# Kernel optimization log

Measured on AMD Instinct MI355X. Metric: run time of the kernel, lower is better.

## Reference

```python
"""One inference step of a hybrid diffusion / flow-matching trunk (DEPTH layers).

Each layer: adaLN-modulated pre-RMSNorm -> single combined input projection whose
columns are split between two parallel head groups (differential attention with
QK-norm and 2-D axial rotary on latent tokens; short gated depthwise width-3
convolution) -> concat -> one output projection -> gated residual; then an
adaLN-modulated pre-RMSNorm -> SwiGLU MLP with a centred depthwise width-3
convolution between up-projection and activation -> gated residual.
Context tokens use c_ctx for modulation and read only context tokens; latent
tokens use c and attend in one softmax to all latent keys plus all context keys.

Inputs:
  x_prompt (BATCH, SEQ, D_MODEL)         context tokens of group (i)
  x_sample (DEC_BATCH, DEC_SEQ, D_MODEL) noisy latent tokens of group (ii)
  cache_k  (DEC_BATCH, DEPTH, PAST_LEN, N_HEADS, 2, HEAD_DIM) cached context keys (QK-normed, no position)
  cache_v  (DEC_BATCH, DEPTH, PAST_LEN, N_HEADS, V_DIM)       cached context values
  c        (DEC_BATCH, D_MODEL) conditioning vectors, c_ctx (D_MODEL,) context modulation vector
  weights stacked over a leading DEPTH axis.
Returns (y_prompt, y_sample, new_k, new_v):
  y_prompt (BATCH, SEQ, D_MODEL), y_sample (DEC_BATCH, DEC_SEQ, D_MODEL),
  new_k (BATCH, DEPTH, SEQ, N_HEADS, 2, HEAD_DIM), new_v (BATCH, DEPTH, SEQ, N_HEADS, V_DIM).
"""
import math
import jax, jax.numpy as jnp
from jax import lax

D_MODEL = 1024
BATCH = 16
SEQ = 256
DEPTH = 2
DEC_BATCH = 2
DEC_SEQ = 2048
PAST_LEN = 256

GRID_W = 64
D_MIX = D_MODEL
D_ATTN = D_MIX // 2
D_CONV = D_MIX - D_ATTN
N_HEADS = 4
HEAD_DIM = D_ATTN // (2 * N_HEADS)
V_DIM = 2 * HEAD_DIM
CONV_W = 3
D_FF = 2816
ROPE_BASE = 10000.0
EPS = 1e-6
Q_BLOCK = 128
N_MOD = 6
D_IN = 3 * D_ATTN + 3 * D_CONV
SPLITS = (D_ATTN, 2 * D_ATTN, 3 * D_ATTN, 3 * D_ATTN + D_CONV, 3 * D_ATTN + 2 * D_CONV)


def _rmsnorm(x, g):
    xf = x.astype(jnp.float32)
    r = lax.rsqrt(jnp.mean(xf * xf, axis=-1, keepdims=True) + EPS)
    return (xf * r).astype(x.dtype) * g


def _dwconv3(u, w):
    up = jnp.pad(u, ((0, 0), (1, 1), (0, 0)))
    return up[:, :-2] * w[0] + up[:, 1:-1] * w[1] + up[:, 2:] * w[2]


def _grid_angles(n_tok):
    rows = n_tok // GRID_W
    row = jnp.repeat(jnp.arange(rows, dtype=jnp.float32), GRID_W)
    col = jnp.tile(jnp.arange(GRID_W, dtype=jnp.float32), rows)
    n_freq = HEAD_DIM // 4
    inv = ROPE_BASE ** (-jnp.arange(n_freq, dtype=jnp.float32) / n_freq)
    return row[:, None] * inv[None], col[:, None] * inv[None]


def _rot_axis(x, ang):
    half = x.shape[-1] // 2
    cos = jnp.cos(ang)[None, :, None, None, :].astype(x.dtype)
    sin = jnp.sin(ang)[None, :, None, None, :].astype(x.dtype)
    x1, x2 = x[..., :half], x[..., half:]
    return jnp.concatenate([x1 * cos - x2 * sin, x2 * cos + x1 * sin], axis=-1)


def _rope_2d(x, ang_row, ang_col):
    h = HEAD_DIM // 2
    return jnp.concatenate([_rot_axis(x[..., :h], ang_row), _rot_axis(x[..., h:], ang_col)], axis=-1)


def _diff_attention(q, k, v, lam):
    bsz, lq = q.shape[:2]
    nb = lq // Q_BLOCK
    qb = q.reshape(bsz, nb, Q_BLOCK, N_HEADS, 2, HEAD_DIM).transpose(1, 0, 2, 3, 4, 5)
    scale = HEAD_DIM ** -0.5

    def block(qblk):
        s = jnp.einsum('bqhsd,bkhsd->bhsqk', qblk, k).astype(jnp.float32) * scale
        p = jax.nn.softmax(s, axis=-1)
        a = p[:, :, 0] - lam * p[:, :, 1]
        return jnp.einsum('bhqk,bkhe->bqhe', a.astype(v.dtype), v)

    o = lax.map(block, qb)
    return o.transpose(1, 0, 2, 3, 4).reshape(bsz, lq, N_HEADS, V_DIM)


def setup_inputs(seed: int = 0) -> dict:
    key = jax.random.key(seed)
    ks = jax.random.split(key, 24)
    f32 = jnp.float32
    nrm = lambda k, shape, s: jax.random.normal(k, shape, f32) * s
    return {
        'x_prompt': nrm(ks[0], (BATCH, SEQ, D_MODEL), 1.0),
        'x_sample': nrm(ks[1], (DEC_BATCH, DEC_SEQ, D_MODEL), 1.0),
        'cache_k': nrm(ks[2], (DEC_BATCH, DEPTH, PAST_LEN, N_HEADS, 2, HEAD_DIM), 1.0),
        'cache_v': nrm(ks[3], (DEC_BATCH, DEPTH, PAST_LEN, N_HEADS, V_DIM), 1.0),
        'c': nrm(ks[4], (DEC_BATCH, D_MODEL), 1.0),
        'c_ctx': nrm(ks[5], (D_MODEL,), 1.0),
        'w_mod': nrm(ks[6], (DEPTH, D_MODEL, N_MOD * D_MODEL), D_MODEL ** -0.5),
        'b_mod': nrm(ks[7], (DEPTH, N_MOD * D_MODEL), 0.02),
        'norm1_g': 1.0 + nrm(ks[8], (DEPTH, D_MODEL), 0.02),
        'w_in': nrm(ks[9], (DEPTH, D_MODEL, D_IN), D_MODEL ** -0.5),
        'q_norm_g': 1.0 + nrm(ks[10], (DEPTH, HEAD_DIM), 0.02),
        'k_norm_g': 1.0 + nrm(ks[11], (DEPTH, HEAD_DIM), 0.02),
        'lambda_q1': nrm(ks[12], (DEPTH, HEAD_DIM), 0.1),
        'lambda_k1': nrm(ks[13], (DEPTH, HEAD_DIM), 0.1),
        'lambda_q2': nrm(ks[14], (DEPTH, HEAD_DIM), 0.1),
        'lambda_k2': nrm(ks[15], (DEPTH, HEAD_DIM), 0.1),
        'subln_g': 1.0 + nrm(ks[16], (DEPTH, V_DIM), 0.02),
        'conv_w': nrm(ks[17], (DEPTH, CONV_W, D_CONV), CONV_W ** -0.5),
        'conv_norm_g': 1.0 + nrm(ks[18], (DEPTH, D_CONV), 0.02),
        'w_out': nrm(ks[19], (DEPTH, D_MIX, D_MODEL), D_MIX ** -0.5),
        'norm2_g': 1.0 + nrm(ks[20], (DEPTH, D_MODEL), 0.02),
        'w_up': nrm(ks[21], (DEPTH, D_MODEL, 2 * D_FF), D_MODEL ** -0.5),
        'ffn_conv_w': nrm(ks[22], (DEPTH, CONV_W, 2 * D_FF), CONV_W ** -0.5),
        'w_down': nrm(ks[23], (DEPTH, D_FF, D_MODEL), D_FF ** -0.5),
    }


def reference(x_prompt, x_sample, cache_k, cache_v, c, c_ctx, w_mod, b_mod, norm1_g, w_in,
              q_norm_g, k_norm_g, lambda_q1, lambda_k1, lambda_q2, lambda_k2, subln_g,
              conv_w, conv_norm_g, w_out, norm2_g, w_up, ffn_conv_w, w_down):

    def layer(l, x, cvec, ctx_kv, ang):
        m = (jax.nn.silu(cvec) @ w_mod[l] + b_mod[l])[..., None, :]
        sh1, sc1, g1, sh2, sc2, g2 = jnp.split(m, N_MOD, axis=-1)
        h = _rmsnorm(x, norm1_g[l]) * (1 + sc1) + sh1
        bsz, n = x.shape[:2]
        q, k, v, bg, cg, xc = jnp.split(h @ w_in[l], SPLITS, axis=-1)
        q = _rmsnorm(q.reshape(bsz, n, N_HEADS, 2, HEAD_DIM), q_norm_g[l])
        k = _rmsnorm(k.reshape(bsz, n, N_HEADS, 2, HEAD_DIM), k_norm_g[l])
        v = v.reshape(bsz, n, N_HEADS, V_DIM)
        if ang is None:
            k_all, v_all = k, v
        else:
            q = _rope_2d(q, *ang)
            k = _rope_2d(k, *ang)
            k_all = jnp.concatenate([ctx_kv[0], k], axis=1)
            v_all = jnp.concatenate([ctx_kv[1], v], axis=1)
        lam_init = 0.8 - 0.6 * math.exp(-0.3 * l)
        f = lambda a: a.astype(jnp.float32)
        lam = (jnp.exp(jnp.sum(f(lambda_q1[l]) * f(lambda_k1[l])))
               - jnp.exp(jnp.sum(f(lambda_q2[l]) * f(lambda_k2[l]))) + lam_init)
        o = _diff_attention(q, k_all, v_all, lam)
        o = (_rmsnorm(o, subln_g[l]) * (1.0 - lam_init)).reshape(bsz, n, D_ATTN)
        y = _rmsnorm(bg * _dwconv3(cg * xc, conv_w[l]), conv_norm_g[l])
        x = x + g1 * (jnp.concatenate([o, y], axis=-1) @ w_out[l])
        h2 = _rmsnorm(x, norm2_g[l]) * (1 + sc2) + sh2
        a, b = jnp.split(_dwconv3(h2 @ w_up[l], ffn_conv_w[l]), 2, axis=-1)
        x = x + g2 * ((jax.nn.silu(a) * b) @ w_down[l])
        return x, k, v

    xp = x_prompt
    ks_new, vs_new = [], []
    for l in range(DEPTH):
        xp, k_l, v_l = layer(l, xp, c_ctx, None, None)
        ks_new.append(k_l)
        vs_new.append(v_l)
    y_prompt = xp
    new_k = jnp.stack(ks_new, axis=1)
    new_v = jnp.stack(vs_new, axis=1)

    ang = _grid_angles(x_sample.shape[1])
    xs = x_sample
    for l in range(DEPTH):
        xs, _, _ = layer(l, xs, c, (cache_k[:, l], cache_v[:, l]), ang)
    y_sample = xs

    return (y_prompt, y_sample, new_k, new_v)
```

## Files before the change

kernel.hip:

```cpp
#include <hip/hip_runtime.h>
#include <hip/hip_cooperative_groups.h>
#include <cstdio>
#include <cstdint>
#include <math.h>
namespace cg = cooperative_groups;
#define GAS __attribute__((address_space(1)))
#define LAS __attribute__((address_space(3)))
namespace pg8 {
#define PG8_LAS __attribute__((address_space(3)))
typedef unsigned short bf16_t;
typedef short bf16x8 __attribute__((ext_vector_type(8)));
typedef float f32x4 __attribute__((ext_vector_type(4)));
typedef unsigned u32x4 __attribute__((ext_vector_type(4)));
constexpr int BM = 256, BK = 64, HALF = 128, HTB = HALF * BK * 2  , STAGE_BYTES = 8 * HTB, NXCD = 8, WGM = 8;

__host__ __device__ __forceinline__ int lds_byte(int r, int c) { const int st = (r >> 4) * 2 + (c >> 5), rr = r & 15, cc = c & 31, ob = rr * 64 + cc * 2; return st * 1024 + (ob ^ (((ob >> 9) & 1) << 5)); }
__host__ __device__ __forceinline__ void stage_rc(int b, int& R, int& C) { const int st = b / 1024, sb = b % 1024, swz = sb ^ (((sb >> 9) & 1) << 5); R = (st >> 1) * 16 + swz / 64; C = (st & 1) * 32 + (swz % 64) / 2; }
__host__ __device__ __forceinline__ int perm32(int rho) { const int n = rho >> 4, i = rho & 15; return 8 * (i >> 2) + 4 * n + (i & 3); }

struct Unit { int pm, pn; };
struct Gemm { const bf16_t* A; const bf16_t* Bt; int M, N, K; };

struct StaticOrder {
    int nM, nN, nwg, G, c;
    __host__ __device__ void init(int M, int N, int G_, int c_) { nM = M / BM; nN = N / BM; nwg = nM * nN; G = G_; c = c_; }
    __host__ __device__ bool next(int i, Unit& u) const {
        const long L = (long)i * G + c; if (L >= nwg) return false;
        int wgid = (int)L; { const int q = nwg / NXCD, r = nwg % NXCD, xcd = wgid % NXCD, off = wgid / NXCD; wgid = (xcd < r ? xcd * (q + 1) : r * (q + 1) + (xcd - r) * q) + off; }
        const int nig = WGM * nN, gid = wgid / nig, fm = gid * WGM, gsz = (nM - fm) < WGM ? (nM - fm) : WGM;
        u.pm = fm + ((wgid % nig) % gsz); u.pn = (wgid % nig) / gsz; return true;
    }
    __device__ __forceinline__ int arow(int pm) const { return pm * BM; }
    __device__ __forceinline__ void a_ready(const Unit&) const {}
    __device__ __forceinline__ void done(const Unit&) const {}
};
struct OrderUp : StaticOrder {
    __device__ __forceinline__ int arow(int pm) const { return pm < 16 ? pm * BM : 4096 + ((pm - 16) / 9) * 2048 + ((pm - 16) % 9) * 254 - 1; }
};

__device__ __forceinline__ unsigned cvt_pk_bf16(float lo, float hi) { unsigned r; asm volatile("v_cvt_pk_bf16_f32 %0, %1, %2" : "=v"(r) : "v"(lo), "v"(hi)); return r; }
__device__ __forceinline__ u32x4 pair16(f32x4 v0, f32x4 v1) {
    const unsigned ax = cvt_pk_bf16(v0[0], v0[1]), ay = cvt_pk_bf16(v0[2], v0[3]), bx = cvt_pk_bf16(v1[0], v1[1]), by = cvt_pk_bf16(v1[2], v1[3]);
    const auto rx = __builtin_amdgcn_permlane16_swap(ax, bx, false, false); const auto ry = __builtin_amdgcn_permlane16_swap(ay, by, false, false);
    return (u32x4){rx[0], ry[0], rx[1], ry[1]};
}
__device__ __forceinline__ int pair16_col(int fq) { return 16 * (fq & 1) + 8 * (fq >> 1); }
__device__ __forceinline__ void unpair16(u32x4 q, f32x4& v0, f32x4& v1) {
    const auto rx = __builtin_amdgcn_permlane16_swap(q[0], q[2], false, false); const auto ry = __builtin_amdgcn_permlane16_swap(q[1], q[3], false, false);
    v0 = (f32x4){__uint_as_float(rx[0] << 16), __uint_as_float(rx[0] & 0xffff0000u), __uint_as_float(ry[0] << 16), __uint_as_float(ry[0] & 0xffff0000u)};
    v1 = (f32x4){__uint_as_float(rx[1] << 16), __uint_as_float(rx[1] & 0xffff0000u), __uint_as_float(ry[1] << 16), __uint_as_float(ry[1] & 0xffff0000u)};
}
template <int AI, int XIN, int OUT> struct EpiRes {
    static constexpr bool PERM = false, AFTER_DRAIN = false;
    const float* xin0; const float* xin1; bf16_t* xr; float* out; const float* gate;
    bf16_t* xa; const float* gnext; const float* scnext; float* rowss;
    struct Pre { u32x4 q[XIN == 1 ? AI : 1][4][2]; };
    __device__ __forceinline__ void pre(const Unit& u, int wr, int wc, int fr, int fq, Pre& p) const {
        if (XIN == 1) { const int r0 = u.pm * (AI * HALF), colp = u.pn * BM + wc * 32 + pair16_col(fq);
#pragma unroll
            for (int ai = 0; ai < AI; ++ai)
#pragma unroll
                for (int m = 0; m < 4; ++m)
#pragma unroll
                    for (int bj = 0; bj < 2; ++bj) p.q[ai][m][bj] = *(const u32x4*)(xr + (size_t)(r0 + ai * HALF + wr * 64 + m * 16 + fr) * 1024 + colp + bj * HALF); }
    }
    __device__ __forceinline__ void operator()(const f32x4 (&acc)[AI][2][4][2], const Unit& u, int wr, int wc, int fr_, int fq_, const Pre& pre) const {
        int fr = fr_, fq = fq_; asm volatile("" : "+v"(fr), "+v"(fq));
        const int r0 = u.pm * (AI * HALF);
        const float* xb = (r0 < 4096) ? xin0 + (size_t)r0 * 1024 : xin1 + (size_t)(r0 - 4096) * 1024;
        const int grp = (r0 < 4096) ? 0 : 1 + ((r0 - 4096) >> 11);
        const int col0 = u.pn * BM + wc * 32 + 4 * fq, colp = u.pn * BM + wc * 32 + pair16_col(fq);
        f32x4 gv[2][2], gs[2][2];
#pragma unroll
        for (int bj = 0; bj < 2; ++bj)
#pragma unroll
            for (int n = 0; n < 2; ++n) { const int c = col0 + bj * HALF + n * 16; gv[bj][n] = *(const f32x4*)(gate + (size_t)grp * 6144 + c);
                if (xa) gs[bj][n] = *(const f32x4*)(gnext + c) * (*(const f32x4*)(scnext + (size_t)grp * 6144 + c) + 1.f); else gs[bj][n] = gv[bj][n]; }
        f32x4 xin[XIN == 0 ? AI : 1][4][2][2];
        if (XIN == 0) {
#pragma unroll
            for (int ai = 0; ai < AI; ++ai)
#pragma unroll
                for (int m = 0; m < 4; ++m)
#pragma unroll
                    for (int bj = 0; bj < 2; ++bj) { const int rl = ai * HALF + wr * 64 + m * 16 + fr;
                        xin[ai][m][bj][0] = *(const f32x4*)(xb + (size_t)rl * 1024 + col0 + bj * HALF); xin[ai][m][bj][1] = *(const f32x4*)(xb + (size_t)rl * 1024 + col0 + bj * HALF + 16); } }
#pragma unroll
        for (int ai = 0; ai < AI; ++ai)
#pragma unroll
            for (int m = 0; m < 4; ++m) { const int rl = ai * HALF + wr * 64 + m * 16 + fr; float ssq = 0.f;
#pragma unroll
                for (int bj = 0; bj < 2; ++bj) { f32x4 xv[2], o[2], yv[2];
                    if (XIN == 0) { xv[0] = xin[XIN == 0 ? ai : 0][m][bj][0]; xv[1] = xin[XIN == 0 ? ai : 0][m][bj][1]; }
                    else unpair16(pre.q[ai][m][bj], xv[0], xv[1]);
#pragma unroll
                    for (int n = 0; n < 2; ++n) { o[n] = xv[n] + gv[bj][n] * acc[ai][bj][m][n];
                        if (OUT == 0) __builtin_nontemporal_store(o[n], (f32x4*)(out + (size_t)(r0 + rl) * 1024 + col0 + bj * HALF + n * 16));
                        if (xa) { ssq += (o[n][0] * o[n][0] + o[n][1] * o[n][1]) + (o[n][2] * o[n][2] + o[n][3] * o[n][3]); yv[n] = o[n] * gs[bj][n]; } }
                    if (OUT == 1) *(u32x4*)(xr + (size_t)(r0 + rl) * 1024 + colp + bj * HALF) = pair16(o[0], o[1]);
                    if (xa) *(u32x4*)(xa + (size_t)(r0 + rl) * 1024 + colp + bj * HALF) = pair16(yv[0], yv[1]); }
                if (xa) { ssq += __shfl_xor(ssq, 16); ssq += __shfl_xor(ssq, 32); if (fq == 0) atomicAdd(rowss + r0 + rl, ssq); } }
    }
};
typedef _Float16 h2_t __attribute__((ext_vector_type(2)));
template <int CTRL> __device__ __forceinline__ h2_t dpph(h2_t old, h2_t src) {
    return __builtin_bit_cast(h2_t, __builtin_amdgcn_update_dpp(__builtin_bit_cast(int, old), __builtin_bit_cast(int, src), CTRL, 0xf, 0xf, false)); }
__device__ __forceinline__ h2_t pkh(float a, float b) { return __builtin_bit_cast(h2_t, __builtin_amdgcn_cvt_pkrtz(a, b)); }
struct EpiSwiglu {
    static constexpr bool PERM = true, AFTER_DRAIN = false;
    const float* cw; bf16_t* act; PG8_LAS float* edge; const float* rowss; const float* bias;
    __device__ __forceinline__ void operator()(f32x4 (&acc)[2][2][4][2], const Unit& u, int wr, int wc, int fr_, int fq_) const {
        int fr = fr_, fq = fq_; asm volatile("" : "+v"(fr), "+v"(fq));
        int row0, vlo = 0, vhi = 256, olo = 0, ohi = 256;
        if (u.pm < 16) row0 = u.pm * 256;
        else { const int b = (u.pm - 16) / 9, i = (u.pm - 16) % 9, t0 = 254 * i - 1; row0 = 4096 + 2048 * b + t0; vlo = (i == 0) ? 1 : 0; vhi = (2048 - t0) < 256 ? (2048 - t0) : 256; olo = 1; ohi = vhi < 255 ? vhi : 255; }
        h2_t U[2][2][4][2][2];
        {
            const int grp = u.pm < 16 ? 0 : 1 + (u.pm - 16) / 9;
            const bool need_mask = vlo > 0 || vhi < 256;
            f32x4 bv[2][2];
#pragma unroll
            for (int bj = 0; bj < 2; ++bj)
#pragma unroll
                for (int n = 0; n < 2; ++n) bv[bj][n] = *(const f32x4*)(bias + (size_t)grp * 5632 + u.pn * BM + bj * HALF + wc * 32 + 8 * fq + 4 * n);
            if (!need_mask) {
#pragma unroll
                for (int ai = 0; ai < 2; ++ai)
#pragma unroll
                    for (int m = 0; m < 4; ++m) { const float rs = rsqrtf(rowss[row0 + ai * HALF + wr * 64 + m * 16 + fr] * (1.f / 1024.f) + 1e-6f);
#pragma unroll
                        for (int bj = 0; bj < 2; ++bj)
#pragma unroll
                            for (int n = 0; n < 2; ++n) { const f32x4 v = acc[ai][bj][m][n] * rs + bv[bj][n]; U[ai][bj][m][n][0] = pkh(v[0], v[1]); U[ai][bj][m][n][1] = pkh(v[2], v[3]); } }
            } else {
#pragma unroll
                for (int ai = 0; ai < 2; ++ai)
#pragma unroll
                    for (int m = 0; m < 4; ++m) { const int rho = ai * HALF + wr * 64 + m * 16 + fr; const bool ok = rho >= vlo && rho < vhi;
                        const float rs = rsqrtf(rowss[row0 + rho] * (1.f / 1024.f) + 1e-6f);
#pragma unroll
                        for (int bj = 0; bj < 2; ++bj)
#pragma unroll
                            for (int n = 0; n < 2; ++n) { f32x4 v = acc[ai][bj][m][n] * rs + bv[bj][n]; v[0] = ok ? v[0] : 0.f; v[1] = ok ? v[1] : 0.f; v[2] = ok ? v[2] : 0.f; v[3] = ok ? v[3] : 0.f;
                                U[ai][bj][m][n][0] = pkh(v[0], v[1]); U[ai][bj][m][n][1] = pkh(v[2], v[3]); } }
            }
        }
#pragma unroll
        for (int ai = 0; ai < 2; ++ai) { const int seg = ai * 2 + wr;
#pragma unroll
            for (int bj = 0; bj < 2; ++bj)
#pragma unroll
                for (int n = 0; n < 2; ++n) {
                    if (fr == 0)  { PG8_LAS h2_t* p = (PG8_LAS h2_t*)(edge + ((seg * 2 + 0) * 4 + wc) * 64 + (bj * 2 + n) * 16 + fq * 4); p[0] = U[ai][bj][0][n][0]; p[1] = U[ai][bj][0][n][1]; }
                    if (fr == 15) { PG8_LAS h2_t* p = (PG8_LAS h2_t*)(edge + ((seg * 2 + 1) * 4 + wc) * 64 + (bj * 2 + n) * 16 + fq * 4); p[0] = U[ai][bj][3][n][0]; p[1] = U[ai][bj][3][n][1]; } } }
        asm volatile("s_waitcnt lgkmcnt(0)" ::: "memory"); __builtin_amdgcn_s_barrier(); asm volatile("" ::: "memory");
        const int cj = u.pn * HALF + wc * 32 + 8 * fq;
        const h2_t zero2 = {(_Float16)0.f, (_Float16)0.f};
        uint2 keep[2][4];
#pragma unroll
        for (int n = 0; n < 2; ++n) {
            h2_t w[3][2][2];
#pragma unroll
            for (int tp = 0; tp < 3; ++tp)
#pragma unroll
                for (int bj = 0; bj < 2; ++bj) { const f32x4 wf = *(const f32x4*)(cw + tp * 5632 + bj * 2816 + cj + 4 * n); w[tp][bj][0] = pkh(wf[0], wf[1]); w[tp][bj][1] = pkh(wf[2], wf[3]); }
#pragma unroll
            for (int ai = 0; ai < 2; ++ai) { const int seg = ai * 2 + wr;
                h2_t above[2][2], below[2][2];
#pragma unroll
                for (int bj = 0; bj < 2; ++bj)
#pragma unroll
                    for (int p = 0; p < 2; ++p) {
                        above[bj][p] = seg > 0 ? ((const PG8_LAS h2_t*)(edge + (((seg - 1) * 2 + 1) * 4 + wc) * 64 + (bj * 2 + n) * 16 + fq * 4))[p] : zero2;
                        below[bj][p] = seg < 3 ? ((const PG8_LAS h2_t*)(edge + (((seg + 1) * 2 + 0) * 4 + wc) * 64 + (bj * 2 + n) * 16 + fq * 4))[p] : zero2; }
#pragma unroll
                for (int m = 0; m < 4; ++m) { const int rho = ai * HALF + wr * 64 + m * 16 + fr;
                    h2_t c[2][2];
#pragma unroll
                    for (int bj = 0; bj < 2; ++bj)
#pragma unroll
                        for (int p = 0; p < 2; ++p) { const h2_t cur = U[ai][bj][m][n][p];
                            const h2_t oldu = (m > 0) ? dpph<0x121>(U[ai][bj][m > 0 ? m - 1 : 0][n][p], U[ai][bj][m > 0 ? m - 1 : 0][n][p]) : above[bj][p];
                            const h2_t up = dpph<0x111>(oldu, cur);
                            const h2_t oldd = (m < 3) ? dpph<0x12F>(U[ai][bj][m < 3 ? m + 1 : 3][n][p], U[ai][bj][m < 3 ? m + 1 : 3][n][p]) : below[bj][p];
                            const h2_t dn = dpph<0x101>(oldd, cur);
                            c[bj][p] = w[1][bj][p] * cur + w[0][bj][p] * up + w[2][bj][p] * dn; }
                    float r[4];
#pragma unroll
                    for (int e = 0; e < 4; ++e) { const float x = (float)c[0][e >> 1][e & 1], y = (float)c[1][e >> 1][e & 1];
                        r[e] = x * __builtin_amdgcn_rcpf(1.f + __builtin_amdgcn_exp2f(-1.4426950408889634f * x)) * y; }
                    uint2 o; o.x = cvt_pk_bf16(r[0], r[1]); o.y = cvt_pk_bf16(r[2], r[3]);
                    if (n == 0) keep[ai][m] = o;
                    else { u32x4 q; q.x = keep[ai][m].x; q.y = keep[ai][m].y; q.z = o.x; q.w = o.y;
                        if (rho >= olo && rho < ohi) *(u32x4*)(act + (size_t)(row0 + rho) * 2816 + cj) = q; } }
            }
        }
    }
};
template <class Epi, class Sched, bool ALIGN_EPI = false, bool SP2 = false>
__device__ __forceinline__ void gemm_phase(PG8_LAS unsigned char* lds, const Gemm g, const Sched& S, const Epi& E) {
    int tid_ = threadIdx.x; asm volatile("" : "+v"(tid_));
    const int tid = tid_, wid = __builtin_amdgcn_readfirstlane(tid >> 6), lane = tid & 63, wr = wid >> 2, wc = wid & 3, fr = lane & 15, fq = lane >> 4;
    const int K = g.K, nt = K / BK;
    unsigned voffA[2], voffB[2];
#pragma unroll
    for (int i = 0; i < 2; ++i) { int R, C; stage_rc(tid * 16 + i * 8192, R, C); const int Rb = Epi::PERM ? ((R & ~31) + perm32(R & 31)) : R;
        voffA[i] = (unsigned)(R * K + C) * 2u; voffB[i] = (unsigned)(Rb * K + C) * 2u; }
    const size_t kstep = (size_t)(BK * 2);
    const size_t hstep = (size_t)HALF * K * 2;
    const size_t tstep = 2 * hstep;
    const unsigned ldsw = (unsigned)wid * 1024u;
    const int aoff = lds_byte(wr * 64 + fr, fq * 8), boff = lds_byte(wc * 32 + fr, fq * 8);
#define PG8_SA(b, h) (((b) * 2 + (h)) * HTB)
#define PG8_SB(b, h) ((4 + (b) * 2 + (h)) * HTB)
#define PG8_STAGE(bufoff, gbase, voff) do { _Pragma("unroll") for (int _i = 0; _i < 2; ++_i) \
        __builtin_amdgcn_global_load_lds((const unsigned*)((const char*)(gbase) + (voff)[_i]), (PG8_LAS unsigned*)(lds + (bufoff) + ldsw + _i * 8192), 16, 0, 0); } while (0)
#define PG8_LDA(dst, b, h) do { _Pragma("unroll") for (int m = 0; m < 4; ++m) _Pragma("unroll") for (int k = 0; k < 2; ++k) dst[m][k] = *(const PG8_LAS bf16x8*)(lds + PG8_SA(b, h) + aoff + m * 2048 + k * 1024); } while (0)
#define PG8_LDB(dst, b, h) do { _Pragma("unroll") for (int n = 0; n < 2; ++n) _Pragma("unroll") for (int k = 0; k < 2; ++k) dst[n][k] = *(const PG8_LAS bf16x8*)(lds + PG8_SB(b, h) + boff + n * 2048 + k * 1024); } while (0)
#define PG8_MMA(ai, bj, At, Bt) do { __builtin_amdgcn_s_setprio(1); _Pragma("unroll") for (int m = 0; m < 4; ++m) _Pragma("unroll") for (int n = 0; n < 2; ++n) _Pragma("unroll") for (int k = 0; k < 2; ++k) \
        acc[ai][bj][m][n] = __builtin_amdgcn_mfma_f32_16x16x32_bf16(Bt[n][k], At[m][k], acc[ai][bj][m][n], 0, 0, 0); __builtin_amdgcn_s_setprio(0); } while (0)
#define PG8_WAIT_V(n) asm volatile("s_waitcnt vmcnt(" #n ")" ::: "memory")
#define PG8_WAIT_L(n) asm volatile("s_waitcnt lgkmcnt(" #n ")" ::: "memory")
#define PG8_BAR __builtin_amdgcn_s_barrier()
#define PG8_SCHED __builtin_amdgcn_sched_barrier(0)
    Unit cur, nxt; int ui = 0;
    if (!S.next(0, cur)) return;
    f32x4 acc[2][2][4][2];
#pragma unroll
    for (int a = 0; a < 2; ++a)
#pragma unroll
        for (int b = 0; b < 2; ++b)
#pragma unroll
            for (int m = 0; m < 4; ++m)
#pragma unroll
                for (int n = 0; n < 2; ++n) acc[a][b][m][n] = (f32x4){0.f, 0.f, 0.f, 0.f};
    bf16x8 At[4][2], B0[2][2], B1[2][2];
    const char* cA = (const char*)g.A + (size_t)S.arow(cur.pm) * (size_t)K * 2; const char* cB = (const char*)g.Bt + (size_t)cur.pn * tstep;
    S.a_ready(cur);
    if constexpr (SP2) {
        PG8_STAGE(PG8_SB(0, 0), cB, voffB); PG8_STAGE(PG8_SB(0, 1), cB + hstep, voffB); PG8_STAGE(PG8_SA(0, 0), cA, voffA); PG8_STAGE(PG8_SA(0, 1), cA + hstep, voffA);
        if (wr == 1) PG8_BAR;
        PG8_WAIT_V(2); PG8_BAR;
        PG8_STAGE(PG8_SB(1, 0), cB + kstep, voffB); PG8_STAGE(PG8_SA(1, 0), cA + kstep, voffA); PG8_STAGE(PG8_SB(1, 1), cB + hstep + kstep, voffB);
        PG8_WAIT_V(6); PG8_BAR;
    } else {
        PG8_STAGE(PG8_SB(0, 0), cB, voffB); PG8_STAGE(PG8_SA(0, 0), cA, voffA); PG8_STAGE(PG8_SB(0, 1), cB + hstep, voffB); PG8_STAGE(PG8_SA(0, 1), cA + hstep, voffA);
        if (wr == 1) PG8_BAR;
        PG8_WAIT_V(4); PG8_BAR;
        PG8_STAGE(PG8_SB(1, 0), cB + kstep, voffB); PG8_STAGE(PG8_SA(1, 0), cA + kstep, voffA); PG8_STAGE(PG8_SB(1, 1), cB + hstep + kstep, voffB);
        PG8_WAIT_V(6); PG8_BAR;
    }
    for (;;) {
        const bool has_next = S.next(ui + 1, nxt);
        const char* nA = has_next ? (const char*)g.A + (size_t)S.arow(nxt.pm) * (size_t)K * 2 : cA; const char* nB = has_next ? (const char*)g.Bt + (size_t)nxt.pn * tstep : cB;
        for (int t = 0; t < nt; t += 2) {
            const bool last = (t == nt - 2);
            const char* a1 = cA + (size_t)(t + 1) * kstep;
            const char* a2 = last ? nA : cA + (size_t)(t + 2) * kstep; const char* b2 = last ? nB : cB + (size_t)(t + 2) * kstep;
            const char* a3 = a2 + kstep; const char* b3 = b2 + kstep;
            if (last && has_next) S.a_ready(nxt);
            if constexpr (SP2) {
            PG8_LDB(B0, 0, 0); PG8_LDB(B1, 0, 1); PG8_SCHED; PG8_LDA(At, 0, 0); PG8_STAGE(PG8_SA(1, 1), a1 + hstep, voffA);
            PG8_WAIT_V(8); PG8_WAIT_L(0); PG8_BAR; PG8_MMA(0, 0, At, B0); PG8_MMA(0, 1, At, B1); PG8_BAR; PG8_SCHED;
            PG8_LDA(At, 0, 1); PG8_STAGE(PG8_SB(0, 0), b2, voffB); PG8_STAGE(PG8_SB(0, 1), b2 + hstep, voffB); PG8_STAGE(PG8_SA(0, 0), a2, voffA);
            PG8_WAIT_V(8); PG8_WAIT_L(0); PG8_BAR; PG8_MMA(1, 0, At, B0); PG8_MMA(1, 1, At, B1); PG8_BAR; PG8_SCHED;
            PG8_LDB(B0, 1, 0); PG8_LDB(B1, 1, 1); PG8_SCHED; PG8_LDA(At, 1, 0); PG8_STAGE(PG8_SA(0, 1), a2 + hstep, voffA);
            PG8_WAIT_V(8); PG8_WAIT_L(0); PG8_BAR; PG8_MMA(0, 0, At, B0); PG8_MMA(0, 1, At, B1); PG8_BAR; PG8_SCHED;
            PG8_LDA(At, 1, 1); PG8_STAGE(PG8_SB(1, 0), b3, voffB); PG8_STAGE(PG8_SB(1, 1), b3 + hstep, voffB); PG8_STAGE(PG8_SA(1, 0), a3, voffA);
            PG8_WAIT_V(8); PG8_WAIT_L(0); PG8_BAR; PG8_MMA(1, 0, At, B0); PG8_MMA(1, 1, At, B1); PG8_BAR; PG8_SCHED;
            } else {
            PG8_LDB(B0, 0, 0); PG8_SCHED; PG8_LDA(At, 0, 0); PG8_STAGE(PG8_SA(1, 1), a1 + hstep, voffA);
            PG8_WAIT_L(8); PG8_BAR; PG8_WAIT_L(0); PG8_MMA(0, 0, At, B0); PG8_BAR; PG8_SCHED;
            PG8_LDB(B1, 0, 1); PG8_STAGE(PG8_SB(0, 0), b2, voffB);
            PG8_BAR; PG8_WAIT_L(0); PG8_MMA(0, 1, At, B1); PG8_BAR;
            PG8_LDA(At, 0, 1); PG8_STAGE(PG8_SA(0, 0), a2, voffA);
            PG8_BAR; PG8_WAIT_L(0); PG8_MMA(1, 0, At, B0); PG8_BAR; PG8_SCHED;
            PG8_STAGE(PG8_SB(0, 1), b2 + hstep, voffB);
            PG8_WAIT_V(6); PG8_BAR; PG8_MMA(1, 1, At, B1); PG8_BAR;
            PG8_LDB(B0, 1, 0); PG8_SCHED; PG8_LDA(At, 1, 0); PG8_STAGE(PG8_SA(0, 1), a2 + hstep, voffA);
            PG8_WAIT_L(8); PG8_BAR; PG8_WAIT_L(0); PG8_MMA(0, 0, At, B0); PG8_BAR; PG8_SCHED;
            PG8_LDB(B1, 1, 1); PG8_STAGE(PG8_SB(1, 0), b3, voffB);
            PG8_BAR; PG8_WAIT_L(0); PG8_MMA(0, 1, At, B1); PG8_BAR;
            PG8_LDA(At, 1, 1); PG8_STAGE(PG8_SA(1, 0), a3, voffA);
            PG8_BAR; PG8_WAIT_L(0); PG8_MMA(1, 0, At, B0); PG8_BAR; PG8_SCHED;
            PG8_STAGE(PG8_SB(1, 1), b3 + hstep, voffB);
            PG8_WAIT_V(6); PG8_BAR; PG8_MMA(1, 1, At, B1); PG8_BAR;
            }
        }
        if constexpr (ALIGN_EPI) { if (wr == 0) PG8_BAR; }
        if constexpr (!Epi::AFTER_DRAIN) { E(acc, cur, wr, wc, fr, fq); S.done(cur); }
        if (!has_next) break;
#pragma unroll
        for (int a = 0; a < 2; ++a)
#pragma unroll
            for (int b = 0; b < 2; ++b)
#pragma unroll
                for (int m = 0; m < 4; ++m)
#pragma unroll
                    for (int n = 0; n < 2; ++n) acc[a][b][m][n] = (f32x4){0.f, 0.f, 0.f, 0.f};
        cur = nxt; cA = nA; cB = nB; ++ui;
        if constexpr (ALIGN_EPI) { if (wr == 1) PG8_BAR; }
    }
    PG8_WAIT_V(0);
    if constexpr (!ALIGN_EPI) { if (wr == 0) PG8_BAR; }
    PG8_BAR;
    if constexpr (Epi::AFTER_DRAIN) { E.fused(acc, cur, wr, wc, fr, fq, lds, wid, lane); S.done(cur); }
#undef PG8_SA
#undef PG8_SB
#undef PG8_STAGE
#undef PG8_LDA
#undef PG8_LDB
#undef PG8_MMA
#undef PG8_WAIT_V
#undef PG8_WAIT_L
#undef PG8_BAR
#undef PG8_SCHED
}
struct HalfOrder {
    int nM, nN, nwg, G, c;
    __host__ __device__ void init(int M, int N, int G_, int c_) { nM = M / HALF; nN = N / BM; nwg = nM * nN; G = G_; c = c_; }
    __host__ __device__ bool next(int i, Unit& u) const {
        const long L = (long)i * G + c; if (L >= nwg) return false;
        int wgid = (int)L; { const int q = nwg / NXCD, r = nwg % NXCD, xcd = wgid % NXCD, off = wgid / NXCD; wgid = (xcd < r ? xcd * (q + 1) : r * (q + 1) + (xcd - r) * q) + off; }
        const int nig = WGM * nN, gid = wgid / nig, fm = gid * WGM, gsz = (nM - fm) < WGM ? (nM - fm) : WGM;
        u.pm = fm + ((wgid % nig) % gsz); u.pn = (wgid % nig) / gsz; return true;
    }
    __device__ __forceinline__ int arow(int pm) const { return pm * HALF; }
};
struct HalfOrderMix : HalfOrder {
    __host__ __device__ bool next(int i, Unit& u) const { if (!HalfOrder::next(i, u)) return false; u.pm = (u.pm + 32 * i) % nM; return true; }
};
constexpr int PH_STG = 3 * HTB;
template <class Epi, class Sched, bool MMA_FIRST>
__device__ __forceinline__ void gemm_phase_h_impl(PG8_LAS unsigned char* lds, const Gemm g, const Sched& S, const Epi& E) {
    int tid_ = threadIdx.x; asm volatile("" : "+v"(tid_));
    const int tid = tid_, wid = __builtin_amdgcn_readfirstlane(tid >> 6), lane = tid & 63, wr = wid >> 2, wc = wid & 3, fr = lane & 15, fq = lane >> 4;
    const int K = g.K, nt = K / BK;
    unsigned voffA[2], voffB[2];
#pragma unroll
    for (int i = 0; i < 2; ++i) { int R, C; stage_rc(tid * 16 + i * 8192, R, C); const int Rb = Epi::PERM ? ((R & ~31) + perm32(R & 31)) : R;
        voffA[i] = (unsigned)(R * K + C) * 2u; voffB[i] = (unsigned)(Rb * K + C) * 2u; }
    const size_t kstep = (size_t)(BK * 2), hstep = (size_t)HALF * K * 2, tstepB = 2 * hstep;
    const unsigned ldsw = (unsigned)wid * 1024u;
    const int aoff = lds_byte(wr * 64 + fr, fq * 8), boff = lds_byte(wc * 32 + fr, fq * 8);
#define PH_STAGE(bufoff, gbase, voff) do { _Pragma("unroll") for (int _i = 0; _i < 2; ++_i) \
        __builtin_amdgcn_global_load_lds((const unsigned*)((const char*)(gbase) + (voff)[_i]), (PG8_LAS unsigned*)(lds + (bufoff) + ldsw + _i * 8192), 16, 0, 0); } while (0)
#define PH_STAGE3(so, ga, gb) do { PH_STAGE((so), ga, voffA); PH_STAGE((so) + HTB, gb, voffB); PH_STAGE((so) + 2 * HTB, (gb) + hstep, voffB); } while (0)
#define PH_LDALL(so, At, B0, B1) do { \
        _Pragma("unroll") for (int n = 0; n < 2; ++n) _Pragma("unroll") for (int k = 0; k < 2; ++k) B0[n][k] = *(const PG8_LAS bf16x8*)(lds + (so) + HTB + boff + n * 2048 + k * 1024); \
        _Pragma("unroll") for (int n = 0; n < 2; ++n) _Pragma("unroll") for (int k = 0; k < 2; ++k) B1[n][k] = *(const PG8_LAS bf16x8*)(lds + (so) + 2 * HTB + boff + n * 2048 + k * 1024); \
        _Pragma("unroll") for (int m = 0; m < 4; ++m) _Pragma("unroll") for (int k = 0; k < 2; ++k) At[m][k] = *(const PG8_LAS bf16x8*)(lds + (so) + aoff + m * 2048 + k * 1024); } while (0)
#define PH_MMA(bj, At, Bt) do { _Pragma("unroll") for (int m = 0; m < 4; ++m) _Pragma("unroll") for (int n = 0; n < 2; ++n) _Pragma("unroll") for (int k = 0; k < 2; ++k) \
        acc[0][bj][m][n] = __builtin_amdgcn_mfma_f32_16x16x32_bf16(Bt[n][k], At[m][k], acc[0][bj][m][n], 0, 0, 0); } while (0)
#define PH_SYNC6() do { __builtin_amdgcn_s_waitcnt(0x0076); asm volatile("" ::: "memory"); __builtin_amdgcn_s_barrier(); __builtin_amdgcn_sched_barrier(0); } while (0)
#define PH_SYNC0() do { __builtin_amdgcn_s_waitcnt(0x0070); asm volatile("" ::: "memory"); __builtin_amdgcn_s_barrier(); __builtin_amdgcn_sched_barrier(0); } while (0)
    Unit cur, nxt; int ui = 0;
    if (!S.next(0, cur)) return;
    f32x4 acc[1][2][4][2];
#pragma unroll
    for (int b = 0; b < 2; ++b)
#pragma unroll
        for (int m = 0; m < 4; ++m)
#pragma unroll
            for (int n = 0; n < 2; ++n) acc[0][b][m][n] = (f32x4){0.f, 0.f, 0.f, 0.f};
    bf16x8 Xa[4][2], Xb0[2][2], Xb1[2][2], Ya[4][2], Yb0[2][2], Yb1[2][2];
    const char* cA = (const char*)g.A + (size_t)S.arow(cur.pm) * (size_t)K * 2; const char* cB = (const char*)g.Bt + (size_t)cur.pn * tstepB;
    typename Epi::Pre pre; E.pre(cur, wr, wc, fr, fq, pre);
    int s0 = 0, s1 = PH_STG, s2 = 2 * PH_STG;
    PH_STAGE3(s0, cA, cB); PH_STAGE3(s1, cA + kstep, cB + kstep); PH_STAGE3(s2, cA + 2 * kstep, cB + 2 * kstep);
    PH_SYNC6();
    PH_LDALL(s0, Xa, Xb0, Xb1);
    __builtin_amdgcn_s_waitcnt(0xC07F);
    for (;;) {
        const bool has_next = S.next(ui + 1, nxt);
        const char* nA = has_next ? (const char*)g.A + (size_t)S.arow(nxt.pm) * (size_t)K * 2 : cA; const char* nB = has_next ? (const char*)g.Bt + (size_t)nxt.pn * tstepB : cB;
        for (int t = 0; t < nt; t += 2) {
            const int t3 = t + 3, t4 = t + 4;
            const char* a3 = t3 < nt ? cA + (size_t)t3 * kstep : nA + (size_t)(t3 - nt) * kstep; const char* b3 = t3 < nt ? cB + (size_t)t3 * kstep : nB + (size_t)(t3 - nt) * kstep;
            const char* a4 = t4 < nt ? cA + (size_t)t4 * kstep : nA + (size_t)(t4 - nt) * kstep; const char* b4 = t4 < nt ? cB + (size_t)t4 * kstep : nB + (size_t)(t4 - nt) * kstep;
            if constexpr (!MMA_FIRST) {
                PH_SYNC6();
                PH_STAGE3(s0, a3, b3);
                PH_LDALL(s1, Ya, Yb0, Yb1);
                __builtin_amdgcn_sched_barrier(0);
                __builtin_amdgcn_s_setprio(1); PH_MMA(0, Xa, Xb0); PH_MMA(1, Xa, Xb1); __builtin_amdgcn_s_setprio(0);
                PH_SYNC6();
                PH_STAGE3(s1, a4, b4);
                PH_LDALL(s2, Xa, Xb0, Xb1);
                __builtin_amdgcn_sched_barrier(0);
                __builtin_amdgcn_s_setprio(1); PH_MMA(0, Ya, Yb0); PH_MMA(1, Ya, Yb1); __builtin_amdgcn_s_setprio(0);
            } else {
                PH_SYNC6();
                __builtin_amdgcn_s_setprio(1); PH_MMA(0, Xa, Xb0); __builtin_amdgcn_s_setprio(0);
                __builtin_amdgcn_sched_barrier(0);
                PH_STAGE3(s0, a3, b3);
                PH_LDALL(s1, Ya, Yb0, Yb1);
                __builtin_amdgcn_sched_barrier(0);
                __builtin_amdgcn_s_setprio(1); PH_MMA(1, Xa, Xb1); __builtin_amdgcn_s_setprio(0);
                PH_SYNC6();
                __builtin_amdgcn_s_setprio(1); PH_MMA(0, Ya, Yb0); __builtin_amdgcn_s_setprio(0);
                __builtin_amdgcn_sched_barrier(0);
                PH_STAGE3(s1, a4, b4);
                PH_LDALL(s2, Xa, Xb0, Xb1);
                __builtin_amdgcn_sched_barrier(0);
                __builtin_amdgcn_s_setprio(1); PH_MMA(1, Ya, Yb1); __builtin_amdgcn_s_setprio(0);
            }
            { const int o0 = s0, o1 = s1; s0 = s2; s1 = o0; s2 = o1; }
        }
        E(acc, cur, wr, wc, fr, fq, pre);
        if (!has_next) break;
#pragma unroll
        for (int b = 0; b < 2; ++b)
#pragma unroll
            for (int m = 0; m < 4; ++m)
#pragma unroll
                for (int n = 0; n < 2; ++n) acc[0][b][m][n] = (f32x4){0.f, 0.f, 0.f, 0.f};
        cur = nxt; cA = nA; cB = nB; ++ui;
        E.pre(cur, wr, wc, fr, fq, pre);
    }
    PH_SYNC0();
#undef PH_STAGE
#undef PH_STAGE3
#undef PH_LDALL
#undef PH_MMA
#undef PH_SYNC6
#undef PH_SYNC0
}
template <class Epi, class Sched>
__device__ __forceinline__ void gemm_phase_h(PG8_LAS unsigned char* lds, const Gemm g, const Sched& S, const Epi& E) {
    if (__builtin_amdgcn_readfirstlane(threadIdx.x >> 8) == 0) gemm_phase_h_impl<Epi, Sched, false>(lds, g, S, E);
    else gemm_phase_h_impl<Epi, Sched, true>(lds, g, S, E);
}
}
#define XB_TMO      128
#define XB_XCNT(j)  (256  + 64 * (j))
#define XB_XSUB(j)  (1280 + 64 * (j))
#define XB_XGEN(j)  (2304 + 64 * (j))
#define XB_TOP      3328
#define XB_TOPGEN   3392
#define XCD_BAR_WORDS 3456
#define XB_SPIN_CAP (1u << 18)

__device__ __forceinline__ unsigned xb_ld(unsigned* p)              { return __hip_atomic_load(p, __ATOMIC_RELAXED, __HIP_MEMORY_SCOPE_AGENT); }
__device__ __forceinline__ unsigned xb_add(unsigned* p, unsigned v) { return __hip_atomic_fetch_add(p, v, __ATOMIC_RELAXED, __HIP_MEMORY_SCOPE_AGENT); }
__device__ __forceinline__ unsigned xb_xcc_id() { return (unsigned)__builtin_amdgcn_s_getreg((3 << 11) | 20) & 0xFu; }
#define XB_SPIN(cond, bar) do { unsigned _sp = 0; while (cond) { __builtin_amdgcn_s_sleep(1); \
    if ((++_sp & 255u) == 0u) { if (xb_ld(&(bar)[XB_TMO])) break; if (_sp > XB_SPIN_CAP) { atomicAdd(&(bar)[XB_TMO], 1u); break; } } } } while (0)

struct XcdBarrier {
    unsigned* bar; unsigned x;
    volatile LAS unsigned* st;
};

__device__ __forceinline__ XcdBarrier xcd_barrier_post(unsigned* bar, volatile LAS unsigned* st) {
    XcdBarrier b; b.bar = bar; b.x = xb_xcc_id(); b.st = st;
    if (threadIdx.x == 0) (void)xb_add(&bar[XB_XCNT(b.x)], 1u);
    return b;
}
__device__ __forceinline__ void xcd_barrier_complete(unsigned* bar, unsigned x, unsigned& nloc, unsigned& nx) {
    const unsigned G = gridDim.x * gridDim.y * gridDim.z;
    unsigned sum, cnt, mine, sp = 0u;
    for (;;) {
        sum = 0u; cnt = 0u; mine = 0u;
#pragma unroll
        for (unsigned j = 0; j < 16; ++j) { const unsigned c = xb_ld(&bar[XB_XCNT(j)]); sum += c; cnt += (c > 0u) ? 1u : 0u; mine = (j == x) ? c : mine; }
        if (sum == G) break;
        __builtin_amdgcn_s_sleep(1);
        if ((++sp & 255u) == 0u) { if (xb_ld(&bar[XB_TMO])) break; if (sp > XB_SPIN_CAP) { atomicAdd(&bar[XB_TMO], 1u); break; } }
    }
    nloc = mine > 0u ? mine : 1u; nx = cnt > 0u ? cnt : 1u;
}

__device__ __forceinline__ void xcd_barrier(const XcdBarrier& b) {
    asm volatile("s_waitcnt vmcnt(0)" ::: "memory");
    __syncthreads();
    if (threadIdx.x == 0) {
        unsigned* bar = b.bar;
        __builtin_amdgcn_s_waitcnt(0);
        unsigned nloc = b.st[0], nx = b.st[1];
        if (nloc == 0u) { xcd_barrier_complete(bar, b.x, nloc, nx); b.st[0] = nloc; b.st[1] = nx; }
        const unsigned old = xb_add(&bar[XB_XSUB(b.x)], 1u);
        const unsigned gen = old / nloc;
        if (old + 1u == (gen + 1u) * nloc) {
            __builtin_amdgcn_fence(__ATOMIC_RELEASE, "agent");
            asm volatile("s_waitcnt vmcnt(0)" ::: "memory");
            const unsigned og = xb_add(&bar[XB_TOP], 1u);
            const unsigned tg = og / nx;
            if (og + 1u == (tg + 1u) * nx) xb_add(&bar[XB_TOPGEN], 1u);
            else XB_SPIN(xb_ld(&bar[XB_TOPGEN]) == tg, bar);
            __builtin_amdgcn_fence(__ATOMIC_ACQUIRE, "agent");
            xb_add(&bar[XB_XGEN(b.x)], 1u);
            asm volatile("s_waitcnt vmcnt(0)" ::: "memory");
        } else {
            XB_SPIN(xb_ld(&bar[XB_XGEN(b.x)]) == gen, bar);
            __builtin_amdgcn_fence(__ATOMIC_ACQUIRE, "agent");
            asm volatile("s_waitcnt vmcnt(0)" ::: "memory");
        }
    }
    __syncthreads();
}
typedef unsigned short bf16_t;
typedef unsigned v4u __attribute__((ext_vector_type(4)));
typedef float f32x4 __attribute__((ext_vector_type(4)));
constexpr int D = 1024, NTOK = 8192, NCTX = 4096, DIN = 3072, DFF = 2816, DUP = 5632, NMOD = 6144;
constexpr float EPS = 1e-6f;
constexpr size_t MiB = 1u << 20;
constexpr size_t WS_BAR = 0, BAR_BYTES = 65536;
constexpr size_t WS_LAM = 64 * 1024, WS_ROPE = 72 * 1024, WS_KMAX = 80 * 1024, WS_MOD = 128 * 1024, WS_BIAS1 = 320 * 1024, WS_BIAS2 = 400 * 1024, WS_ROWSS = 576 * 1024;
constexpr int RS_STRIDE = 8704;
constexpr size_t WS_WIN = 1 * MiB, WS_WOUT = 13 * MiB, WS_WUP = 17 * MiB, WS_WDN = 39 * MiB;
constexpr size_t WS_XA = 50 * MiB, WS_ACT = 68 * MiB, WS_U = 112 * MiB;
constexpr size_t WS_BG = 112 * MiB, WS_P = 120 * MiB, WS_Q = 160 * MiB, WS_K = 168 * MiB, WS_V = 177 * MiB, WS_A2 = 186 * MiB;
constexpr size_t WS_XR = 202 * MiB;
constexpr size_t OUT_NK = 8388608, OUT_NV = 12582912;
constexpr int RING_BYTES = 147456, MISC_OFF = RING_BYTES, EDGE_OFF = RING_BYTES + 1024, LDS_BYTES = 159744;
constexpr int NWAVES = 8;

__device__ __forceinline__ float bf2f(bf16_t v) { return __uint_as_float(((unsigned)v) << 16); }
__device__ __forceinline__ unsigned f2bf(float f) { unsigned u = __float_as_uint(f); return (u + 0x7fffu + ((u >> 16) & 1u)) >> 16; }
__device__ __forceinline__ unsigned pk2(float lo, float hi) { return f2bf(lo) | (f2bf(hi) << 16); }
__device__ __forceinline__ int grp_of(int r) { return r < NCTX ? 0 : 1 + ((r - NCTX) >> 11); }
__device__ __forceinline__ int krow_of(int r) { return r < NCTX ? r : NCTX + ((r - NCTX) >> 11) * 2304 + 256 + ((r - NCTX) & 2047); }
__device__ __forceinline__ float silu_f(float x) { return x / (1.f + expf(-x)); }
__device__ __forceinline__ float wave_sum(float v) {
#pragma unroll
    for (int o = 1; o < 64; o <<= 1) v += __shfl_xor(v, o);
    return v;
}
__device__ __forceinline__ float wave_max(float v) {
#pragma unroll
    for (int o = 1; o < 64; o <<= 1) v = fmaxf(v, __shfl_xor(v, o));
    return v;
}
#define LDS_WAIT() asm volatile("s_waitcnt lgkmcnt(0)" ::: "memory")

struct Args { const float* in[24]; float* out; unsigned char* ws; };
struct KA {
    __device__ __forceinline__ const float* operator[](int i) const { const __attribute__((address_space(4))) unsigned char* k = (const __attribute__((address_space(4))) unsigned char*)__builtin_amdgcn_kernarg_segment_ptr(); asm volatile("" : "+s"(k)); return ((const float* const __attribute__((address_space(4)))*)k)[i]; }
};
struct AV {
    KA in;
    __device__ __forceinline__ float* out_() const { return (float*)in[24]; }
    __device__ __forceinline__ unsigned char* ws_() const { return (unsigned char*)in[25]; }
};

__device__ __forceinline__ void p0_transpose_load(f32x4 (&wv)[8], const float* W, int N, int item, int lane) {
    const int nblk = N / 32, kb = item / nblk, nb = item % nblk, k0 = 64 * kb, n0 = 32 * nb;
#pragma unroll
    for (int i = 0; i < 8; ++i) wv[i] = __builtin_nontemporal_load((const f32x4*)&W[(size_t)(k0 + i * 8 + (lane >> 3)) * N + n0 + (lane & 7) * 4]);
}
template <int MAP> __device__ __forceinline__ void p0_transpose_item(const f32x4 (&wv)[8], int K, int N, bf16_t* WT, LAS float* scr, int item, int lane) {
    const int nblk = N / 32, kb = item / nblk, nb = item % nblk, k0 = 64 * kb, n0 = 32 * nb;
#pragma unroll
    for (int i = 0; i < 8; ++i) { LAS float* d = scr + (i * 8 + (lane >> 3)) * 33 + (lane & 7) * 4; d[0] = wv[i][0]; d[1] = wv[i][1]; d[2] = wv[i][2]; d[3] = wv[i][3]; }
    LDS_WAIT(); asm volatile("" ::: "memory");
    const int c = lane & 7;
#pragma unroll
    for (int j = 0; j < 4; ++j) { const int n = (lane >> 3) + 8 * j; const LAS float* s = scr + (8 * c) * 33 + n;
        v4u o; o.x = pk2(s[0 * 33], s[1 * 33]); o.y = pk2(s[2 * 33], s[3 * 33]); o.z = pk2(s[4 * 33], s[5 * 33]); o.w = pk2(s[6 * 33], s[7 * 33]);
        int prow = n0 + n; if (MAP == 1) { const int bj = prow / DFF, j = prow - bj * DFF; prow = (j >> 7) * 256 + bj * 128 + (j & 127); }
        if (MAP == 2) { if (prow < 1024) { const int w = prow & 255, d = w & 63; prow = (prow & ~255) + (d >> 5) * 128 + (w >> 6) * 32 + (d & 31); }
                        else if (prow >= 2048) { const int x = prow >= 2560, j = prow - (x ? 2560 : 2048); prow = (8 + (j >> 7)) * 256 + x * 128 + (j & 127); } }
        *(v4u*)(WT + (size_t)prow * K + k0 + 8 * c) = o; }
    LDS_WAIT(); asm volatile("" ::: "memory");
}

__device__ __forceinline__ void kmax_update(unsigned* p, float v) { atomicMax(p, __float_as_uint(v)); }
namespace pg8 {
template <int AI> struct EpiInProj {
    static constexpr bool PERM = false, AFTER_DRAIN = false;
    struct Pre {}; __device__ __forceinline__ void pre(const Unit&, int, int, int, int, Pre&) const {}
    int l; const float* qg; const float* kg; const float* rope; bf16_t* Q; bf16_t* K; bf16_t* V; bf16_t* BG; bf16_t* P; float* out; unsigned* kmax; const float* rowss; const float* bias;
    __device__ __forceinline__ void operator()(f32x4 (&acc)[AI][2][4][2], const Unit& u, int wr, int wc, int fr_, int fq_, const Pre&) const {
        int fr = fr_, fq = fq_; asm volatile("" : "+v"(fr), "+v"(fq));
        const int r0 = u.pm * (AI * HALF), pn = u.pn; const bool ctx = r0 < 4096;
        const int seqb = ctx ? 0 : (r0 - 4096) >> 11;
        { f32x4 bv[2][2];
#pragma unroll
          for (int bj = 0; bj < 2; ++bj)
#pragma unroll
              for (int n = 0; n < 2; ++n) bv[bj][n] = *(const f32x4*)(bias + (size_t)(ctx ? 0 : 1 + seqb) * 3072 + pn * BM + bj * HALF + wc * 32 + n * 16 + 4 * fq);
#pragma unroll
          for (int ai = 0; ai < AI; ++ai)
#pragma unroll
              for (int m = 0; m < 4; ++m) { const float rs = rsqrtf(rowss[r0 + ai * HALF + wr * 64 + m * 16 + fr] * (1.f / 1024.f) + EPS);
#pragma unroll
                  for (int bj = 0; bj < 2; ++bj)
#pragma unroll
                      for (int n = 0; n < 2; ++n) acc[ai][bj][m][n] = acc[ai][bj][m][n] * rs + bv[bj][n]; } }
        if (pn < 4) {
            const bool isk = pn >= 2; const float* gw = isk ? kg : qg;
            f32x4 g[2][2];
#pragma unroll
            for (int bj = 0; bj < 2; ++bj)
#pragma unroll
                for (int n = 0; n < 2; ++n) g[bj][n] = *(const f32x4*)(gw + 32 * bj + 16 * n + 4 * fq);
            const int cb = 256 * (pn & 1) + 64 * wc + 4 * fq;
            float kmx = 0.f;
            f32x4 rcs[AI][4][2][2];
            if (!ctx) {
#pragma unroll
                for (int ai = 0; ai < AI; ++ai)
#pragma unroll
                    for (int m = 0; m < 4; ++m) { const int t = (r0 + ai * HALF + wr * 64 + m * 16 + fr - 4096) & 2047;
#pragma unroll
                        for (int bj = 0; bj < 2; ++bj) { const int pos = bj ? (t & 63) : (t >> 6);
                            rcs[ai][m][bj][0] = *(const f32x4*)(rope + (pos * 16 + 4 * fq) * 2); rcs[ai][m][bj][1] = *(const f32x4*)(rope + (pos * 16 + 4 * fq) * 2 + 4); } } }
#pragma unroll
            for (int ai = 0; ai < AI; ++ai)
#pragma unroll
                for (int m = 0; m < 4; ++m) { const int row = r0 + ai * HALF + wr * 64 + m * 16 + fr;
                    float ss = 0.f;
#pragma unroll
                    for (int bj = 0; bj < 2; ++bj)
#pragma unroll
                        for (int n = 0; n < 2; ++n) { const f32x4 z = acc[ai][bj][m][n]; ss += (z[0] * z[0] + z[1] * z[1]) + (z[2] * z[2] + z[3] * z[3]); }
                    ss += __shfl_xor(ss, 16); ss += __shfl_xor(ss, 32);
                    const float rs = rsqrtf(ss * (1.f / 64.f) + EPS);
                    f32x4 v[2][2]; float kss = 0.f;
#pragma unroll
                    for (int bj = 0; bj < 2; ++bj)
#pragma unroll
                        for (int n = 0; n < 2; ++n) { v[bj][n] = acc[ai][bj][m][n] * rs * g[bj][n]; const f32x4 q = v[bj][n]; kss += (q[0] * q[0] + q[1] * q[1]) + (q[2] * q[2] + q[3] * q[3]); }
                    if (isk) { kss += __shfl_xor(kss, 16); kss += __shfl_xor(kss, 32); kmx = fmaxf(kmx, kss);
                        if (ctx) { float* nk = out + OUT_NK + ((size_t)((row >> 8) * 2 + l) * 256 + (row & 255)) * 512 + cb;
#pragma unroll
                            for (int bj = 0; bj < 2; ++bj)
#pragma unroll
                                for (int n = 0; n < 2; ++n) __builtin_nontemporal_store(v[bj][n], (f32x4*)(nk + 32 * bj + 16 * n)); } }
                    if (!ctx) {
#pragma unroll
                        for (int bj = 0; bj < 2; ++bj) {
                            const f32x4 cs0 = rcs[ai][m][bj][0], cs1 = rcs[ai][m][bj][1];
                            const float c[4] = {cs0[0], cs0[2], cs1[0], cs1[2]}, s[4] = {cs0[1], cs0[3], cs1[1], cs1[3]};
                            const f32x4 x1 = v[bj][0], x2 = v[bj][1];
#pragma unroll
                            for (int e = 0; e < 4; ++e) { v[bj][0][e] = x1[e] * c[e] - x2[e] * s[e]; v[bj][1][e] = x2[e] * c[e] + x1[e] * s[e]; } } }
                    const int krow = ctx ? row : 4096 + seqb * 2304 + 256 + ((row - 4096) & 2047);
                    bf16_t* dst = (isk ? K + (size_t)krow * 512 : Q + (size_t)row * 512) + cb;
#pragma unroll
                    for (int bj = 0; bj < 2; ++bj) { const u32x4 w = pair16(v[bj][0], v[bj][1]); *(u32x4*)(dst - 4 * fq + 32 * bj + pair16_col(fq)) = w; }
                }
            if (isk) {
                kmx = fmaxf(kmx, __shfl_xor(kmx, 1)); kmx = fmaxf(kmx, __shfl_xor(kmx, 2)); kmx = fmaxf(kmx, __shfl_xor(kmx, 4)); kmx = fmaxf(kmx, __shfl_xor(kmx, 8));
                if (fr == 0 && fq == 0) kmax_update(kmax + l * 256 + (ctx ? (r0 >> 8) : 16 + seqb) * 8 + 4 * (pn & 1) + wc, kmx);
            }
        } else if (pn < 8) {
            const bool isv = pn < 6; const int cb = 256 * (pn & 1) + wc * 32 + 4 * fq;
#pragma unroll
            for (int ai = 0; ai < AI; ++ai)
#pragma unroll
                for (int m = 0; m < 4; ++m) { const int row = r0 + ai * HALF + wr * 64 + m * 16 + fr;
                    const int krow = ctx ? row : 4096 + seqb * 2304 + 256 + ((row - 4096) & 2047);
                    bf16_t* dst = (isv ? V + (size_t)krow * 512 : BG + (size_t)row * 512) + cb;
                    float* nv = out + OUT_NV + ((size_t)((row >> 8) * 2 + l) * 256 + (row & 255)) * 512 + cb;
#pragma unroll
                    for (int bj = 0; bj < 2; ++bj) { const u32x4 w = pair16(acc[ai][bj][m][0], acc[ai][bj][m][1]); *(u32x4*)(dst - 4 * fq + 128 * bj + pair16_col(fq)) = w;
#pragma unroll
                        for (int n = 0; n < 2; ++n) if (isv && ctx) __builtin_nontemporal_store(acc[ai][bj][m][n], (f32x4*)(nv + 128 * bj + 16 * n)); } }
        } else {
            const int cb = 128 * (pn - 8) + wc * 32 + 4 * fq;
#pragma unroll
            for (int ai = 0; ai < AI; ++ai)
#pragma unroll
                for (int m = 0; m < 4; ++m) { const int row = r0 + ai * HALF + wr * 64 + m * 16 + fr;
                    { const u32x4 w = pair16(acc[ai][0][m][0] * acc[ai][1][m][0], acc[ai][0][m][1] * acc[ai][1][m][1]); *(u32x4*)(P + (size_t)row * 512 + cb - 4 * fq + pair16_col(fq)) = w; } }
        }
    }
};
}
__device__ __forceinline__ void phase_prologue(const AV a, LAS unsigned char* lds, int tid, int lane, int wave, int vcu, int G) {
    unsigned char* ws = a.ws_();
    const int bx = blockIdx.x;
    for (int it = bx; it < 256; it += G) {
        LAS float* sc = (LAS float*)lds;
        LAS float* red = (LAS float*)(lds + 12288);
        __syncthreads();
        for (int i = tid; i < 1024; i += 512) { sc[i] = silu_f(a.in[5][i]); sc[1024 + i] = silu_f(a.in[4][i]); sc[2048 + i] = silu_f(a.in[4][1024 + i]); }
        __syncthreads();
        const int l = it >> 7, n0 = (it & 127) * 48, ln = lane < 48 ? lane : 47;
        const float* wp = a.in[6] + (size_t)l * D * NMOD + (size_t)(wave * 128) * NMOD + n0 + ln;
        float a0 = 0.f, a1 = 0.f, a2 = 0.f;
#pragma unroll 32
        for (int k = 0; k < 128; ++k) { const float wv = __builtin_nontemporal_load(&wp[(size_t)k * NMOD]); const int kk = wave * 128 + k; a0 += sc[kk] * wv; a1 += sc[1024 + kk] * wv; a2 += sc[2048 + kk] * wv; }
        red[(wave * 3 + 0) * 64 + lane] = a0; red[(wave * 3 + 1) * 64 + lane] = a1; red[(wave * 3 + 2) * 64 + lane] = a2;
        __syncthreads();
        if (wave < 3 && lane < 48) {
            float s = 0.f;
#pragma unroll
            for (int w = 0; w < 8; ++w) s += red[(w * 3 + wave) * 64 + lane];
            ((float*)(ws + WS_MOD))[((size_t)l * 3 + wave) * NMOD + n0 + lane] = s + a.in[7][l * NMOD + n0 + lane];
        }
        __syncthreads();
    }
    if (bx == G - 1) {
        if (tid < 2) {
            const int l = tid; float s1 = 0.f, s2 = 0.f;
            for (int i = 0; i < 64; ++i) { s1 += a.in[12][l * 64 + i] * a.in[13][l * 64 + i]; s2 += a.in[14][l * 64 + i] * a.in[15][l * 64 + i]; }
            const float lam_init = 0.8f - 0.6f * expf(-0.3f * (float)l);
            float* lam = (float*)(ws + WS_LAM);
            lam[l * 2 + 0] = expf(s1) - expf(s2) + lam_init; lam[l * 2 + 1] = lam_init;
        }
        for (int i = tid; i < 512; i += 512) ((unsigned*)(ws + WS_KMAX))[i] = 0u;
        float* rope = (float*)(ws + WS_ROPE);
        for (int i = tid; i < 64 * 16; i += 512) {
            const int pos = i >> 4, f = i & 15;
            const float ang = (float)pos * powf(10000.f, -(float)f / 16.f);
            rope[i * 2 + 0] = cosf(ang); rope[i * 2 + 1] = sinf(ang);
        }
    }
    for (int i = bx * 512 + tid; i < 4 * RS_STRIDE; i += G * 512) ((float*)(ws + WS_ROWSS))[i] = 0.f;
    LAS float* scr = (LAS float*)(lds + wave * 16384);
    const int gw = vcu * NWAVES + wave, NGW = G * NWAVES;
    constexpr int I_IN = (D / 64) * (DIN / 32), I_OUT = (D / 64) * (D / 32), I_UP = (D / 64) * (DUP / 32), I_DN = (DFF / 64) * (D / 32), I_L = I_IN + I_OUT + I_UP + I_DN;
    auto fetch = [&](f32x4 (&wv)[8], int it) {
        const int l = it / I_L; int r = it % I_L;
        if (r < I_IN) { p0_transpose_load(wv, a.in[9] + (size_t)l * D * DIN, DIN, r, lane); return; } r -= I_IN;
        if (r < I_OUT) { p0_transpose_load(wv, a.in[19] + (size_t)l * D * D, D, r, lane); return; } r -= I_OUT;
        if (r < I_UP) { p0_transpose_load(wv, a.in[21] + (size_t)l * D * DUP, DUP, r, lane); return; } r -= I_UP;
        p0_transpose_load(wv, a.in[23] + (size_t)l * DFF * D, D, r, lane);
    };
    f32x4 nx[8];
    if (gw < 2 * I_L) fetch(nx, gw);
    for (int it = gw; it < 2 * I_L; it += NGW) {
        f32x4 cu[8];
#pragma unroll
        for (int i = 0; i < 8; ++i) cu[i] = nx[i];
        if (it + NGW < 2 * I_L) fetch(nx, it + NGW);
        const int l = it / I_L; int r = it % I_L;
        if (r < I_IN) { p0_transpose_item<2>(cu, D, DIN, (bf16_t*)(ws + WS_WIN) + (size_t)l * DIN * D, scr, r, lane); continue; } r -= I_IN;
        if (r < I_OUT) { p0_transpose_item<0>(cu, D, D, (bf16_t*)(ws + WS_WOUT) + (size_t)l * D * D, scr, r, lane); continue; } r -= I_OUT;
        if (r < I_UP) { p0_transpose_item<1>(cu, D, DUP, (bf16_t*)(ws + WS_WUP) + (size_t)l * DUP * D, scr, r, lane); continue; } r -= I_UP;
        p0_transpose_item<0>(cu, DFF, D, (bf16_t*)(ws + WS_WDN) + (size_t)l * D * DFF, scr, r, lane);
    }
}

__device__ __forceinline__ void phase_prep(const AV a, int lane, int gw, int NGW) {
    unsigned char* ws = a.ws_();
    constexpr int CH = 9, NCI = (DIN + CH - 1) / CH, NCU = (DUP + CH - 1) / CH, NCL = NCI + NCU;
    for (int c = gw; c < 2 * NCL; c += NGW) {
        const int l = c / NCL; int cc = c - l * NCL;
        const bool up = cc >= NCI; if (up) cc -= NCI;
        const int nrows = up ? DUP : DIN, q0 = cc * CH;
        const bf16_t* wt = (up ? (const bf16_t*)(ws + WS_WUP) + (size_t)l * DUP * D : (const bf16_t*)(ws + WS_WIN) + (size_t)l * DIN * D) + lane * 16;
        const float* sh = (const float*)(ws + WS_MOD) + (size_t)l * 3 * NMOD + (up ? 3 * D : 0) + lane * 16;
        v4u w[CH][2];
#pragma unroll
        for (int i = 0; i < CH; ++i) { const int q = q0 + i < nrows ? q0 + i : nrows - 1; w[i][0] = *(const v4u*)(wt + (size_t)q * D); w[i][1] = *(const v4u*)(wt + (size_t)q * D + 8); }
        f32x4 t[3][4];
#pragma unroll
        for (int g = 0; g < 3; ++g)
#pragma unroll
            for (int j = 0; j < 4; ++j) t[g][j] = *(const f32x4*)(sh + (size_t)g * NMOD + 4 * j);
        float* dst = (up ? (float*)(ws + WS_BIAS2) + (size_t)l * 3 * DUP : (float*)(ws + WS_BIAS1) + (size_t)l * 3 * DIN) + (size_t)(lane < 3 ? lane : 0) * nrows;
#pragma unroll
        for (int i = 0; i < CH; ++i) {
            float wv[16];
#pragma unroll
            for (int j = 0; j < 4; ++j) { wv[2 * j] = __uint_as_float(w[i][0][j] << 16); wv[2 * j + 1] = __uint_as_float(w[i][0][j] & 0xffff0000u); wv[8 + 2 * j] = __uint_as_float(w[i][1][j] << 16); wv[8 + 2 * j + 1] = __uint_as_float(w[i][1][j] & 0xffff0000u); }
            float s3[3];
#pragma unroll
            for (int g = 0; g < 3; ++g) { float acc = 0.f;
#pragma unroll
                for (int j = 0; j < 4; ++j) acc += t[g][j][0] * wv[4 * j] + t[g][j][1] * wv[4 * j + 1] + t[g][j][2] * wv[4 * j + 2] + t[g][j][3] * wv[4 * j + 3];
                s3[g] = wave_sum(acc); }
            if (lane < 3 && q0 + i < nrows) dst[q0 + i] = lane == 0 ? s3[0] : (lane == 1 ? s3[1] : s3[2]);
        }
    }
    const float* g1 = a.in[8];
    f32x4 gn[4];
#pragma unroll
    for (int j = 0; j < 4; ++j) gn[j] = *(const f32x4*)(g1 + 4 * lane + 256 * j);
    for (int rb = gw; rb < NTOK; rb += 4 * NGW) {
        f32x4 v[4][4], mul[4][4];
#pragma unroll
        for (int i = 0; i < 4; ++i) { const int r = rb + i * NGW < NTOK ? rb + i * NGW : rb;
            const float* x = r < NCTX ? a.in[0] + (size_t)r * D : a.in[1] + (size_t)(r - NCTX) * D;
            const float* sc = (const float*)(ws + WS_MOD) + (size_t)grp_of(r) * NMOD + D;
#pragma unroll
            for (int j = 0; j < 4; ++j) { v[i][j] = __builtin_nontemporal_load((const f32x4*)(x + 4 * lane + 256 * j)); mul[i][j] = *(const f32x4*)(sc + 4 * lane + 256 * j); } }
#pragma unroll
        for (int i = 0; i < 4; ++i)
#pragma unroll
            for (int j = 0; j < 4; ++j) { asm volatile("" : "+v"(v[i][j]), "+v"(mul[i][j])); }
#pragma unroll
        for (int i = 0; i < 4; ++i) { const int r = rb + i * NGW;
            if (r < NTOK) {
                float ss = 0.f;
#pragma unroll
                for (int j = 0; j < 4; ++j) ss += (v[i][j].x * v[i][j].x + v[i][j].y * v[i][j].y) + (v[i][j].z * v[i][j].z + v[i][j].w * v[i][j].w);
                ss = wave_sum(ss);
                if (lane == 0) ((float*)(ws + WS_ROWSS))[r] = ss;
                bf16_t* o = (bf16_t*)(ws + WS_XA) + (size_t)r * D;
#pragma unroll
                for (int j = 0; j < 4; ++j) { const int c = 4 * lane + 256 * j;
                    const f32x4 y = v[i][j] * gn[j] * (mul[i][j] + 1.f);
                    uint2 w2; w2.x = pk2(y.x, y.y); w2.y = pk2(y.z, y.w); *(uint2*)(o + c) = w2; } } }
    }
}

__device__ __forceinline__ void step_cache_rows(const AV a, int l, int lane, int gw, int NGW) {
    unsigned char* ws = a.ws_();
    for (int i = gw; i < 512; i += NGW) {
        const int b = i >> 8, pos = i & 255;
        const float* ck = a.in[2] + ((size_t)(b * 2 + l) * 256 + pos) * 512 + lane * 8;
        const float* cv = a.in[3] + ((size_t)(b * 2 + l) * 256 + pos) * 512 + lane * 8;
        const f32x4 k0 = __builtin_nontemporal_load((const f32x4*)ck), k1 = __builtin_nontemporal_load((const f32x4*)(ck + 4)), v0 = __builtin_nontemporal_load((const f32x4*)cv), v1 = __builtin_nontemporal_load((const f32x4*)(cv + 4));
        v4u kw, vw; kw.x = pk2(k0.x, k0.y); kw.y = pk2(k0.z, k0.w); kw.z = pk2(k1.x, k1.y); kw.w = pk2(k1.z, k1.w);
        vw.x = pk2(v0.x, v0.y); vw.y = pk2(v0.z, v0.w); vw.z = pk2(v1.x, v1.y); vw.w = pk2(v1.z, v1.w);
        float kss = (k0.x * k0.x + k0.y * k0.y) + (k0.z * k0.z + k0.w * k0.w) + (k1.x * k1.x + k1.y * k1.y) + (k1.z * k1.z + k1.w * k1.w);
        kss += __shfl_xor(kss, 1); kss += __shfl_xor(kss, 2); kss += __shfl_xor(kss, 4);
        if ((lane & 7) == 0) kmax_update((unsigned*)(ws + WS_KMAX) + l * 256 + (16 + b) * 8 + (lane >> 3), kss);
        *(v4u*)((bf16_t*)(ws + WS_K) + (size_t)(NCTX + b * 2304 + pos) * 512 + lane * 8) = kw;
        *(v4u*)((bf16_t*)(ws + WS_V) + (size_t)(NCTX + b * 2304 + pos) * 512 + lane * 8) = vw;
    }
}
__device__ __forceinline__ void convbr_rows(const AV a, int l, int rbase, int lane, int wave) {
    unsigned char* ws = a.ws_();
    const float* cw = a.in[17] + l * 3 * 512 + lane * 8;
    const float* gn = a.in[18] + l * 512 + lane * 8;
    v4u pc[2], pu[2], pd[2], bg[2];
    const v4u z4 = {0u, 0u, 0u, 0u};
#pragma unroll
    for (int k = 0; k < 2; ++k) { const int r = rbase + 2 * wave + k;
        const bool lat = r >= NCTX; const int t = lat ? ((r - NCTX) & 2047) : (r & 255), len = lat ? 2048 : 256;
        const bf16_t* P = (const bf16_t*)(ws + WS_P) + (size_t)r * 512 + lane * 8;
        pc[k] = *(const v4u*)P; pu[k] = (t > 0) ? *(const v4u*)(P - 512) : z4; pd[k] = (t < len - 1) ? *(const v4u*)(P + 512) : z4;
        bg[k] = *(const v4u*)((const bf16_t*)(ws + WS_BG) + (size_t)r * 512 + lane * 8); }
    float w0[8], w1[8], w2[8], g[8];
#pragma unroll
    for (int j = 0; j < 8; ++j) { w0[j] = cw[j]; w1[j] = cw[512 + j]; w2[j] = cw[1024 + j]; g[j] = gn[j]; }
#pragma unroll
    for (int k = 0; k < 2; ++k) { const int r = rbase + 2 * wave + k;
        float y[8]; float ss = 0.f;
#pragma unroll
        for (int j = 0; j < 8; ++j) {
            const float c = __uint_as_float((j & 1) ? (pc[k][j >> 1] & 0xffff0000u) : (pc[k][j >> 1] << 16)), u = __uint_as_float((j & 1) ? (pu[k][j >> 1] & 0xffff0000u) : (pu[k][j >> 1] << 16));
            const float d = __uint_as_float((j & 1) ? (pd[k][j >> 1] & 0xffff0000u) : (pd[k][j >> 1] << 16)), b = __uint_as_float((j & 1) ? (bg[k][j >> 1] & 0xffff0000u) : (bg[k][j >> 1] << 16));
            y[j] = b * (w0[j] * u + w1[j] * c + w2[j] * d); ss += y[j] * y[j]; }
        ss = wave_sum(ss);
        const float rs = rsqrtf(ss * (1.f / 512.f) + EPS);
        v4u o; o.x = pk2(y[0] * rs * g[0], y[1] * rs * g[1]); o.y = pk2(y[2] * rs * g[2], y[3] * rs * g[3]); o.z = pk2(y[4] * rs * g[4], y[5] * rs * g[5]); o.w = pk2(y[6] * rs * g[6], y[7] * rs * g[7]);
        *(v4u*)((bf16_t*)(ws + WS_A2) + (size_t)r * D + 512 + lane * 8) = o; }
}

namespace att {
using bf16x8 = __attribute__((ext_vector_type(8))) short;
using s16x4  = __attribute__((ext_vector_type(4))) short;
using f32x16 = __attribute__((ext_vector_type(16))) float;
using u32x4  = __attribute__((ext_vector_type(4))) unsigned;
#define KSWZ(row, colB) ((row) * 256 + ((colB) ^ (((row) & 7) << 4)))
#define SBAR() __builtin_amdgcn_sched_barrier(0)
__device__ __forceinline__ int crow(int r, int hi) { return (r & 3) + 8 * (r >> 2) + 4 * hi; }
__device__ __forceinline__ unsigned cvtpk(float lo, float hi) { unsigned r; asm volatile("v_cvt_pk_bf16_f32 %0, %1, %2" : "=v"(r) : "v"(lo), "v"(hi)); return r; }
__device__ __forceinline__ int v_st(int k, int c) { const int kk = (k & ~0xC) | ((k & 4) << 1) | ((k & 8) >> 1); return ((kk >> 3) * 4 + (c >> 5)) * 512 + ((kk & 7) * 32 + (c & 31)) * 2; }
__device__ __forceinline__ int v_rd_base(int lane) { return ((lane & 3) << 3) | (((lane >> 2) & 3) << 6) | (((lane >> 4) & 1) << 5) | (((lane >> 5) & 1) << 8); }
constexpr int v_rd_off(int d0, int ks, int half) { return d0 * 512 + ks * 4096 + half * 2048; }
template <int OFF> __device__ __forceinline__ s16x4 tr_read(int vb) {
    s16x4 r; asm volatile("ds_read_b64_tr_b16 %0, %1 offset:%2" : "=&v"(r) : "v"(vb), "i"(OFF) : "memory"); return r;
}
template <int D0> __device__ __forceinline__ void pv_one(f32x16& od, int vb, bf16x8 pa0, bf16x8 pa1, bf16x8 pa2, bf16x8 pa3) {
    const s16x4 l0 = tr_read<v_rd_off(D0, 0, 0)>(vb), h0 = tr_read<v_rd_off(D0, 0, 1)>(vb), l1 = tr_read<v_rd_off(D0, 1, 0)>(vb), h1 = tr_read<v_rd_off(D0, 1, 1)>(vb);
    const s16x4 l2 = tr_read<v_rd_off(D0, 2, 0)>(vb), h2 = tr_read<v_rd_off(D0, 2, 1)>(vb), l3 = tr_read<v_rd_off(D0, 3, 0)>(vb), h3 = tr_read<v_rd_off(D0, 3, 1)>(vb);
    asm volatile("s_waitcnt lgkmcnt(0)" ::: "memory"); SBAR();
#define PK(L, H) (bf16x8){L[0], L[1], L[2], L[3], H[0], H[1], H[2], H[3]}
    od = __builtin_amdgcn_mfma_f32_32x32x16_bf16(pa0, PK(l0, h0), od, 0, 0, 0);
    od = __builtin_amdgcn_mfma_f32_32x32x16_bf16(pa1, PK(l1, h1), od, 0, 0, 0);
    od = __builtin_amdgcn_mfma_f32_32x32x16_bf16(pa2, PK(l2, h2), od, 0, 0, 0);
    od = __builtin_amdgcn_mfma_f32_32x32x16_bf16(pa3, PK(l3, h3), od, 0, 0, 0);
#undef PK
}
constexpr int LDS_STAGE = 65536, LDS_V = 0, LDS_K = 32768, LDS_P1 = 0, LDS_OT = 65536, LDS_WS = 98304;
constexpr float SC_C = 0.125f * 1.4426950408889634f;

__device__ __forceinline__ void attn_unit(const bf16_t* __restrict__ Qb, const bf16_t* __restrict__ Kh, const bf16_t* __restrict__ Vh, int nk, float kmax2_0, float kmax2_1,
                                          float lam, float lam_init, const float* __restrict__ subg, bf16_t* __restrict__ A2o, LAS unsigned char* lds, const AV a, int layer, int conv_rbase) {
    int tid_ = threadIdx.x; asm volatile("" : "+v"(tid_));
    const int tid = tid_, wave = __builtin_amdgcn_readfirstlane(tid >> 6), lane = tid & 63, r32 = lane & 31, hi = lane >> 5;
    const int qg = wave & 1, s = (wave >> 1) & 1, kh = wave >> 2;
    LAS float* li_l = (LAS float*)(lds + LDS_WS + wave * 256);
    LAS float* lpart = (LAS float*)(lds + LDS_WS + 2048);
    LAS float* OT = (LAS float*)(lds + LDS_OT);
    LAS float* P1 = (LAS float*)(lds + LDS_P1);
    bf16x8 qr[4];
    const bf16_t* Qw = Qb + (size_t)(qg * 32 + r32) * 512 + s * 64 + hi * 8;
    float qss = 0.f;
#pragma unroll
    for (int d0 = 0; d0 < 4; ++d0) { qr[d0] = *(const bf16x8*)(Qw + d0 * 16);
#pragma unroll
        for (int j = 0; j < 8; ++j) { const float q = __uint_as_float(((unsigned)(unsigned short)qr[d0][j]) << 16); qss += q * q; } }
    qss += __shfl_xor(qss, 32);
    const float mC = -(sqrtf(qss * (s ? kmax2_1 : kmax2_0)) * 1.01f) * SC_C;
    const int vb0 = (int)(unsigned)(size_t)(lds + LDS_V) + v_rd_base(lane) + kh * 16384;
    unsigned soff[8];
#pragma unroll
    for (int i = 0; i < 8; ++i) { const int q = (wave & 1) * 8 + i;
        if (wave < 4) { const int sub = 2 * q + (lane >> 5), kk = (sub >> 2) * 8 + ((lane & 31) >> 2), c = (sub & 3) * 32 + (lane & 3) * 8;
                        const int k = (kk & ~0xC) | ((kk & 4) << 1) | ((kk & 8) >> 1); soff[i] = (unsigned)(k * 1024 + c * 2); }
        else          { const int row = q * 4 + (lane >> 4), ch = (lane & 15) ^ (row & 15); soff[i] = (unsigned)(row * 1024 + ch * 16); } }
    const char* gsrc = (const char*)(wave < 4 ? Vh : Kh) + (size_t)(((wave >> 1) & 1) * 64) * 1024;
    const int ldst = (wave >> 1) * 16384 + (wave & 1) * 8192;
#define STAGE(b, key0) do { const char* g_ = gsrc + (size_t)(key0) * 1024; _Pragma("unroll") for (int i = 0; i < 8; ++i) \
        __builtin_amdgcn_global_load_lds((const unsigned*)(g_ + soff[i]), (LAS unsigned*)(lds + (b) * LDS_STAGE + ldst + i * 1024), 16, 0, 0); } while (0)
#define LBARV() do { asm volatile("s_waitcnt vmcnt(0) lgkmcnt(0)" ::: "memory"); __builtin_amdgcn_s_barrier(); asm volatile("" ::: "memory"); } while (0)
    f32x16 o0 = {}, o1 = {}, o2 = {}, o3 = {}; float l = 0.f;
    const int NS = nk >> 7;
    STAGE(0, 0);
    convbr_rows(a, layer, conv_rbase, lane, wave);
    LBARV();
    const int ldsb = (int)(unsigned)(size_t)lds;
    int kad0, kad1, kad2, kad3;
    { const int sw = (r32 & 15) << 4, rb = ldsb + LDS_K + kh * 16384 + r32 * 256, cs = s * 128 + hi * 16;
      kad0 = rb + ((cs + 0 * 32) ^ sw); kad1 = rb + ((cs + 1 * 32) ^ sw); kad2 = rb + ((cs + 2 * 32) ^ sw); kad3 = rb + ((cs + 3 * 32) ^ sw); }
#define KRD(dst, addr, OFF) asm volatile("ds_read_b128 %0, %1 offset:%2" : "=&v"(dst) : "v"(addr), "i"(OFF) : "memory")
#define LWAIT(N) do { asm volatile("s_waitcnt lgkmcnt(%0)" :: "n"(N) : "memory"); SBAR(); } while (0)
#define EXPP(P, r) do { P[r] = __builtin_amdgcn_exp2f(fmaf(P[r], SC_C, mC)); ps += P[r]; } while (0)
#define VGRP(D0, H, G) do { G##a = tr_read<v_rd_off(D0, 2 * (H), 0)>(vb); G##b = tr_read<v_rd_off(D0, 2 * (H), 1)>(vb); G##c = tr_read<v_rd_off(D0, 2 * (H) + 1, 0)>(vb); G##d = tr_read<v_rd_off(D0, 2 * (H) + 1, 1)>(vb); } while (0)
#define PK(L, H) (bf16x8){L[0], L[1], L[2], L[3], H[0], H[1], H[2], H[3]}
#define PK4(P, BASE, OUT) do { unsigned a0 = cvtpk(P[BASE + 0], P[BASE + 1]), a1 = cvtpk(P[BASE + 2], P[BASE + 3]);   \
    unsigned b0_ = cvtpk(P[BASE + 4], P[BASE + 5]), b1_ = cvtpk(P[BASE + 6], P[BASE + 7]);                              \
    auto r0 = __builtin_amdgcn_permlane32_swap(a0, b0_, false, false); auto r1 = __builtin_amdgcn_permlane32_swap(a1, b1_, false, false); \
    u32x4 w = {r0[0], r1[0], r0[1], r1[1]}; OUT = *reinterpret_cast<bf16x8*>(&w); } while (0)
#define MM(A, B, C) C = __builtin_amdgcn_mfma_f32_32x32x16_bf16(A, B, C, 0, 0, 0)
    for (int j = 0; j < NS; ++j) {
        const int b = j & 1, so = b * LDS_STAGE, vb = vb0 + so;
        bf16x8 kA0, kA1, kA2, kA3, kB0, kB1, kB2, kB3;
        s16x4 g0a, g0b, g0c, g0d, g1a, g1b, g1c, g1d, g2a, g2b, g2c, g2d, g3a, g3b, g3c, g3d;
        KRD(kA0, kad0 + so, 0); KRD(kA1, kad1 + so, 0); KRD(kA2, kad2 + so, 0); KRD(kA3, kad3 + so, 0);
        KRD(kB0, kad0 + so, 8192); KRD(kB1, kad1 + so, 8192); KRD(kB2, kad2 + so, 8192); KRD(kB3, kad3 + so, 8192);
        VGRP(0, 0, g0);
        if (j + 1 < NS) STAGE(b ^ 1, (j + 1) * 128);
        f32x16 p0 = {}, p1 = {};
        float ps = 0.f;
        SBAR();
        LWAIT(11); MM(kA0, qr[0], p0); SBAR();
        LWAIT(10); MM(kA1, qr[1], p0); SBAR();
        LWAIT(9);  MM(kA2, qr[2], p0); SBAR();
        LWAIT(8);  MM(kA3, qr[3], p0); SBAR();
        LWAIT(7);  MM(kB0, qr[0], p1); SBAR();
        LWAIT(6);  MM(kB1, qr[1], p1); SBAR(); EXPP(p0, 0); EXPP(p0, 1); EXPP(p0, 2); EXPP(p0, 3); SBAR();
        LWAIT(5);  MM(kB2, qr[2], p1); SBAR(); EXPP(p0, 4); EXPP(p0, 5); EXPP(p0, 6); EXPP(p0, 7); SBAR();
        LWAIT(4);  MM(kB3, qr[3], p1); SBAR(); EXPP(p0, 8); EXPP(p0, 9); EXPP(p0, 10); EXPP(p0, 11); SBAR();
        VGRP(1, 0, g1);
        EXPP(p0, 12); EXPP(p0, 13); EXPP(p0, 14); EXPP(p0, 15);
        bf16x8 pa0, pa1, pa2, pa3;
        PK4(p0, 0, pa0); PK4(p0, 8, pa1);
        SBAR();
        LWAIT(4); MM(pa0, PK(g0a, g0b), o0); SBAR(); EXPP(p1, 0); EXPP(p1, 1); SBAR();
        MM(pa1, PK(g0c, g0d), o0); SBAR(); EXPP(p1, 2); EXPP(p1, 3); SBAR();
        VGRP(2, 0, g2); SBAR();
        LWAIT(4); MM(pa0, PK(g1a, g1b), o1); SBAR(); EXPP(p1, 4); EXPP(p1, 5); SBAR();
        MM(pa1, PK(g1c, g1d), o1); SBAR(); EXPP(p1, 6); EXPP(p1, 7); SBAR();
        VGRP(3, 0, g3); SBAR();
        LWAIT(4); MM(pa0, PK(g2a, g2b), o2); SBAR(); EXPP(p1, 8); EXPP(p1, 9); SBAR();
        MM(pa1, PK(g2c, g2d), o2); SBAR(); EXPP(p1, 10); EXPP(p1, 11); SBAR();
        VGRP(0, 1, g0); SBAR();
        LWAIT(4); MM(pa0, PK(g3a, g3b), o3); SBAR(); EXPP(p1, 12); EXPP(p1, 13); SBAR();
        MM(pa1, PK(g3c, g3d), o3); SBAR(); EXPP(p1, 14); EXPP(p1, 15); SBAR();
        VGRP(1, 1, g1);
        l += ps;
        PK4(p1, 0, pa2); PK4(p1, 8, pa3);
        SBAR();
        LWAIT(4); MM(pa2, PK(g0a, g0b), o0); MM(pa3, PK(g0c, g0d), o0); SBAR();
        VGRP(2, 1, g2); SBAR();
        LWAIT(4); MM(pa2, PK(g1a, g1b), o1); MM(pa3, PK(g1c, g1d), o1); SBAR();
        VGRP(3, 1, g3); SBAR();
        LWAIT(4); MM(pa2, PK(g2a, g2b), o2); MM(pa3, PK(g2c, g2d), o2); SBAR();
        LWAIT(0); MM(pa2, PK(g3a, g3b), o3); MM(pa3, PK(g3c, g3d), o3); SBAR();
        LBARV();
    }
#undef KRD
#undef LWAIT
#undef EXPP
#undef VGRP
#undef PK
#undef PK4
#undef MM
#undef STAGE
#undef LBARV
#define SLOAD(x)
#define SWRITE(x)
#undef SLOAD
#undef SWRITE
    l += __shfl_xor(l, 32);
    const int pair = qg * 2 + s;
    if (kh == 1) {
#pragma unroll
        for (int r = 0; r < 16; ++r) { P1[((pair * 4 + 0) * 16 + r) * 64 + lane] = o0[r]; P1[((pair * 4 + 1) * 16 + r) * 64 + lane] = o1[r];
                                       P1[((pair * 4 + 2) * 16 + r) * 64 + lane] = o2[r]; P1[((pair * 4 + 3) * 16 + r) * 64 + lane] = o3[r]; }
        if (hi == 0) lpart[pair * 32 + r32] = l;
    }
    __syncthreads();
    float rli[16];
    if (kh == 0) {
#pragma unroll
        for (int r = 0; r < 16; ++r) { o0[r] += P1[((pair * 4 + 0) * 16 + r) * 64 + lane]; o1[r] += P1[((pair * 4 + 1) * 16 + r) * 64 + lane];
                                       o2[r] += P1[((pair * 4 + 2) * 16 + r) * 64 + lane]; o3[r] += P1[((pair * 4 + 3) * 16 + r) * 64 + lane]; }
        l += lpart[pair * 32 + r32];
        if (hi == 0) li_l[r32] = l;
        asm volatile("s_waitcnt lgkmcnt(0)" ::: "memory");
        const float wgt = s ? lam : 1.f;
#pragma unroll
        for (int r = 0; r < 16; ++r) rli[r] = wgt / li_l[crow(r, hi)];
        if (s == 1) {
#pragma unroll
            for (int r = 0; r < 16; ++r) { LAS float* row = OT + (qg * 32 + crow(r, hi)) * 128 + r32; row[0] = o0[r] * rli[r]; row[32] = o1[r] * rli[r]; row[64] = o2[r] * rli[r]; row[96] = o3[r] * rli[r]; }
        }
    }
    __syncthreads();
    if (kh == 0 && s == 0) {
#pragma unroll
        for (int r = 0; r < 16; ++r) { LAS float* row = OT + (qg * 32 + crow(r, hi)) * 128 + r32;
            row[0] = o0[r] * rli[r] - row[0]; row[32] = o1[r] * rli[r] - row[32]; row[64] = o2[r] * rli[r] - row[64]; row[96] = o3[r] * rli[r] - row[96]; }
    }
    __syncthreads();
    const float g0 = subg[2 * lane], g1 = subg[2 * lane + 1];
#pragma unroll
    for (int i = 0; i < 8; ++i) { const int row = wave * 8 + i;
        const float x0 = OT[row * 128 + 2 * lane], x1 = OT[row * 128 + 2 * lane + 1];
        const float ss = wave_sum(x0 * x0 + x1 * x1);
        const float rs = rsqrtf(ss * (1.f / 128.f) + EPS) * (1.f - lam_init);
        *(unsigned*)(A2o + (size_t)row * 1024 + 2 * lane) = pk2(x0 * rs * g0, x1 * rs * g1); }
    __syncthreads();
}
#undef KSWZ
#undef SBAR
}

__device__ __forceinline__ void phase_attn(const AV a, int l, LAS unsigned char* lds) {
    unsigned char* ws = a.ws_();
    const int G = gridDim.x;
    const float lam = ((const float*)(ws + WS_LAM))[l * 2], lam_init = ((const float*)(ws + WS_LAM))[l * 2 + 1];
    const float* kmax = (const float*)(ws + WS_KMAX) + l * 256;
    for (int it = blockIdx.x; it < 512; it += G) {
        int r0, kbase, nk, h, seq;
        if (it < 256) { const int b = it >> 7, qb = it & 31; h = (it >> 5) & 3; r0 = NCTX + b * 2048 + qb * 64; kbase = NCTX + b * 2304; nk = 2304; seq = 16 + b; }
        else { const int i2 = it - 256, b = i2 >> 4, qb = i2 & 3; h = (i2 >> 2) & 3; r0 = b * 256 + qb * 64; kbase = b * 256; nk = 256; seq = b; }
        att::attn_unit((const bf16_t*)(ws + WS_Q) + (size_t)r0 * 512 + h * 128, (const bf16_t*)(ws + WS_K) + (size_t)kbase * 512 + h * 128,
                       (const bf16_t*)(ws + WS_V) + (size_t)kbase * 512 + h * 128, nk, kmax[seq * 8 + h * 2], kmax[seq * 8 + h * 2 + 1],
                       lam, lam_init, a.in[16] + l * 128, (bf16_t*)(ws + WS_A2) + (size_t)r0 * D + h * 128, lds, a, l, r0 + 16 * h);
    }
}

template <int L>
__device__ __forceinline__ void layer_body(const AV a, LAS unsigned char* lds, const XcdBarrier& bar) {
    int tid_ = threadIdx.x; asm volatile("" : "+v"(tid_));
    const int lane = tid_ & 63, wave = __builtin_amdgcn_readfirstlane(tid_ >> 6);
    const int G = gridDim.x, bx = blockIdx.x;
    const int vcu = (G % 8 == 0) ? (bx % 8) * (G / 8) + bx / 8 : bx;
    const int gw = vcu * NWAVES + wave, NGW = G * NWAVES;
    constexpr int l = L;
    step_cache_rows(a, l, lane, gw, NGW);
    { unsigned char* ws = a.ws_();
      pg8::Gemm g{(const bf16_t*)(ws + WS_XA), (const bf16_t*)(ws + WS_WIN) + (size_t)l * DIN * D, NTOK, DIN, D}; pg8::HalfOrderMix S; S.init(NTOK, DIN, G, bx);
      pg8::EpiInProj<1> E{l, a.in[10] + l * 64, a.in[11] + l * 64, (const float*)(ws + WS_ROPE), (bf16_t*)(ws + WS_Q), (bf16_t*)(ws + WS_K), (bf16_t*)(ws + WS_V), (bf16_t*)(ws + WS_BG), (bf16_t*)(ws + WS_P), a.out_(), (unsigned*)(ws + WS_KMAX),
                        (const float*)(ws + WS_ROWSS) + (size_t)(l * 2) * RS_STRIDE, (const float*)(ws + WS_BIAS1) + (size_t)l * 3 * DIN};
      pg8::gemm_phase_h<pg8::EpiInProj<1>, pg8::HalfOrderMix>(lds, g, S, E);
    }
    xcd_barrier(bar);
    phase_attn(a, l, lds);
    xcd_barrier(bar);
    { unsigned char* ws = a.ws_(); const float* mod = (const float*)(ws + WS_MOD) + (size_t)l * 3 * NMOD;
      pg8::Gemm g{(const bf16_t*)(ws + WS_A2), (const bf16_t*)(ws + WS_WOUT) + (size_t)l * D * D, NTOK, D, D}; pg8::HalfOrder S; S.init(NTOK, D, G, bx);
      pg8::EpiRes<1, l == 0 ? 0 : 1, 1> E{a.in[0], a.in[1], (bf16_t*)(ws + WS_XR), nullptr, mod + 2 * D, (bf16_t*)(ws + WS_XA), a.in[20] + l * D, mod + 4 * D, (float*)(ws + WS_ROWSS) + (size_t)(l * 2 + 1) * RS_STRIDE};
      pg8::gemm_phase_h<pg8::EpiRes<1, l == 0 ? 0 : 1, 1>, pg8::HalfOrder>(lds, g, S, E);
    }
    xcd_barrier(bar);
    { unsigned char* ws = a.ws_();
      pg8::Gemm g{(const bf16_t*)(ws + WS_XA), (const bf16_t*)(ws + WS_WUP) + (size_t)l * DUP * D, 34 * 256, DUP, D}; pg8::OrderUp S; S.init(34 * 256, DUP, G, bx);
      pg8::EpiSwiglu E{a.in[22] + (size_t)l * 3 * DUP, (bf16_t*)(ws + WS_ACT), (LAS float*)(lds + EDGE_OFF), (const float*)(ws + WS_ROWSS) + (size_t)(l * 2 + 1) * RS_STRIDE, (const float*)(ws + WS_BIAS2) + (size_t)l * 3 * DUP};
      pg8::gemm_phase<pg8::EpiSwiglu, pg8::OrderUp, true, true>(lds, g, S, E);
    }
    xcd_barrier(bar);
    { unsigned char* ws = a.ws_(); const float* mod = (const float*)(ws + WS_MOD) + (size_t)l * 3 * NMOD;
      pg8::Gemm g{(const bf16_t*)(ws + WS_ACT), (const bf16_t*)(ws + WS_WDN) + (size_t)l * D * DFF, NTOK, D, DFF}; pg8::HalfOrder S; S.init(NTOK, D, G, bx);
      const float* modn = (const float*)(ws + WS_MOD) + (size_t)(l + 1) * 3 * NMOD;
      pg8::EpiRes<1, 1, l == 0 ? 1 : 0> E{nullptr, nullptr, (bf16_t*)(ws + WS_XR), a.out_(), mod + 5 * D, l == 0 ? (bf16_t*)(ws + WS_XA) : nullptr, a.in[8] + (l + 1) * D, modn + D, (float*)(ws + WS_ROWSS) + (size_t)((l + 1) * 2) * RS_STRIDE};
      pg8::gemm_phase_h<pg8::EpiRes<1, 1, l == 0 ? 1 : 0>, pg8::HalfOrder>(lds, g, S, E);
    }
}

__global__ void __launch_bounds__(512, 2) mk_fwd(Args args_unused) {
    const AV a{};
    extern __shared__ __attribute__((aligned(16))) unsigned char lds_raw[];
    LAS unsigned char* lds = (LAS unsigned char*)lds_raw;
    volatile LAS unsigned* MISC = (volatile LAS unsigned*)(lds + MISC_OFF);
    const int tid = threadIdx.x, lane = tid & 63, wave = __builtin_amdgcn_readfirstlane(tid >> 6);
    const int G = gridDim.x, bx = blockIdx.x;
    const int vcu = (G % 8 == 0) ? (bx % 8) * (G / 8) + bx / 8 : bx;
    const int gw = vcu * NWAVES + wave, NGW = G * NWAVES;
    unsigned char* ws = a.ws_();
    for (int u = tid; u < 64; u += 512) MISC[u] = 0u;
    __syncthreads();
    XcdBarrier bar = xcd_barrier_post((unsigned*)(ws + WS_BAR) + 4096, MISC + 8);

    phase_prologue(a, lds, tid, lane, wave, vcu, G);
    xcd_barrier(bar);
    { int t_ = threadIdx.x; asm volatile("" : "+v"(t_)); phase_prep(a, t_ & 63, vcu * NWAVES + __builtin_amdgcn_readfirstlane(t_ >> 6), G * NWAVES);
    }
    xcd_barrier(bar);
    layer_body<0>(a, lds, bar);
    xcd_barrier(bar);
    layer_body<1>(a, lds, bar);
}

extern "C" void kernel_launch(void* const* d_in, const int* in_sizes, int n_in, void* d_out, int out_size, void* d_ws, size_t ws_size, hipStream_t stream) {
    static int grid = 0;
    if (grid == 0) {
        int dev = 0, cus = 0, per_cu = 0;
        if (hipGetDevice(&dev) != hipSuccess || hipDeviceGetAttribute(&cus, hipDeviceAttributeMultiprocessorCount, dev) != hipSuccess) { fprintf(stderr, "kernel_launch: device query failed\n"); grid = -1; return; }
        if (hipFuncSetAttribute((const void*)mk_fwd, hipFuncAttributeMaxDynamicSharedMemorySize, LDS_BYTES) != hipSuccess) { fprintf(stderr, "kernel_launch: hipFuncSetAttribute failed\n"); grid = -1; return; }
        if (hipOccupancyMaxActiveBlocksPerMultiprocessor(&per_cu, (const void*)mk_fwd, NWAVES * 64, LDS_BYTES) != hipSuccess || per_cu < 1) { fprintf(stderr, "kernel_launch: occupancy query failed (%d)\n", per_cu); (void)hipGetLastError(); per_cu = 1; }
        if (per_cu > 1) per_cu = 1;
        grid = cus * per_cu;
    }
    if (grid < 0) return;
    (void)hipMemsetAsync((char*)d_ws + WS_BAR + 16384, 0, 16384, stream);
    Args a{};
    for (int i = 0; i < 24; ++i) a.in[i] = (const float*)d_in[i];
    a.out = (float*)d_out; a.ws = (unsigned char*)d_ws;
    void* args[] = {&a};
    hipError_t e = hipLaunchCooperativeKernel((const void*)mk_fwd, dim3(grid), dim3(NWAVES * 64), args, LDS_BYTES, stream);
    if (e != hipSuccess) fprintf(stderr, "kernel_launch: cooperative launch failed: %s (grid %d)\n", hipGetErrorString(e), grid);
}
```

Before: 690.7 us.

## Micro-optimize epilogues, reductions, and attention softmax across the fused kernel

Replaces shuffle-based cross-lane reductions with permlane swaps and DPP, and swaps rsqrtf/division for hardware rsq/rcp intrinsics. The SwiGLU epilogue now stages bias and row sum-of-squares in LDS, prefetched one tile ahead. The input-projection epilogue prefetches bias and row stats in the pre hook, and rope tables are loaded inline. The attention score scale is folded into the Q norm and the max offset into the MFMA accumulator init, and the two differential-attention halves are written to separate LDS buffers to remove a barrier. It also computes the modulation dot products with bf16 dot2, increases LDS, and drops nontemporal stores, which can raise register and LDS pressure and slightly change numerics.

```diff
diff --git a/kernel.hip b/kernel.hip
--- a/kernel.hip
+++ b/kernel.hip
@@ -39,6 +39,10 @@
 };
 
 __device__ __forceinline__ unsigned cvt_pk_bf16(float lo, float hi) { unsigned r; asm volatile("v_cvt_pk_bf16_f32 %0, %1, %2" : "=v"(r) : "v"(lo), "v"(hi)); return r; }
+__device__ __forceinline__ float xsum16(float v) { const auto r = __builtin_amdgcn_permlane16_swap(__float_as_uint(v), __float_as_uint(v), false, false); return __uint_as_float(r[0]) + __uint_as_float(r[1]); }
+__device__ __forceinline__ float xsum32(float v) { const auto r = __builtin_amdgcn_permlane32_swap(__float_as_uint(v), __float_as_uint(v), false, false); return __uint_as_float(r[0]) + __uint_as_float(r[1]); }
+template <int CTRL> __device__ __forceinline__ float dppf(float v) { return __uint_as_float((unsigned)__builtin_amdgcn_update_dpp(0, (int)__float_as_uint(v), CTRL, 0xf, 0xf, true)); }
+__device__ __forceinline__ float rowsum16(float v) { v += dppf<0xB1>(v); v += dppf<0x4E>(v); v += dppf<0x141>(v); v += dppf<0x140>(v); return v; }
 __device__ __forceinline__ u32x4 pair16(f32x4 v0, f32x4 v1) {
     const unsigned ax = cvt_pk_bf16(v0[0], v0[1]), ay = cvt_pk_bf16(v0[2], v0[3]), bx = cvt_pk_bf16(v1[0], v1[1]), by = cvt_pk_bf16(v1[2], v1[3]);
     const auto rx = __builtin_amdgcn_permlane16_swap(ax, bx, false, false); const auto ry = __builtin_amdgcn_permlane16_swap(ay, by, false, false);
@@ -76,30 +80,21 @@
 #pragma unroll
             for (int n = 0; n < 2; ++n) { const int c = col0 + bj * HALF + n * 16; gv[bj][n] = *(const f32x4*)(gate + (size_t)grp * 6144 + c);
                 if (xa) gs[bj][n] = *(const f32x4*)(gnext + c) * (*(const f32x4*)(scnext + (size_t)grp * 6144 + c) + 1.f); else gs[bj][n] = gv[bj][n]; }
-        f32x4 xin[XIN == 0 ? AI : 1][4][2][2];
-        if (XIN == 0) {
-#pragma unroll
-            for (int ai = 0; ai < AI; ++ai)
-#pragma unroll
-                for (int m = 0; m < 4; ++m)
-#pragma unroll
-                    for (int bj = 0; bj < 2; ++bj) { const int rl = ai * HALF + wr * 64 + m * 16 + fr;
-                        xin[ai][m][bj][0] = *(const f32x4*)(xb + (size_t)rl * 1024 + col0 + bj * HALF); xin[ai][m][bj][1] = *(const f32x4*)(xb + (size_t)rl * 1024 + col0 + bj * HALF + 16); } }
 #pragma unroll
         for (int ai = 0; ai < AI; ++ai)
 #pragma unroll
             for (int m = 0; m < 4; ++m) { const int rl = ai * HALF + wr * 64 + m * 16 + fr; float ssq = 0.f;
 #pragma unroll
                 for (int bj = 0; bj < 2; ++bj) { f32x4 xv[2], o[2], yv[2];
-                    if (XIN == 0) { xv[0] = xin[XIN == 0 ? ai : 0][m][bj][0]; xv[1] = xin[XIN == 0 ? ai : 0][m][bj][1]; }
+                    if (XIN == 0) { xv[0] = *(const f32x4*)(xb + (size_t)rl * 1024 + col0 + bj * HALF); xv[1] = *(const f32x4*)(xb + (size_t)rl * 1024 + col0 + bj * HALF + 16); }
                     else unpair16(pre.q[ai][m][bj], xv[0], xv[1]);
 #pragma unroll
                     for (int n = 0; n < 2; ++n) { o[n] = xv[n] + gv[bj][n] * acc[ai][bj][m][n];
-                        if (OUT == 0) __builtin_nontemporal_store(o[n], (f32x4*)(out + (size_t)(r0 + rl) * 1024 + col0 + bj * HALF + n * 16));
+                        if (OUT == 0) *(f32x4*)(out + (size_t)(r0 + rl) * 1024 + col0 + bj * HALF + n * 16) = o[n];
                         if (xa) { ssq += (o[n][0] * o[n][0] + o[n][1] * o[n][1]) + (o[n][2] * o[n][2] + o[n][3] * o[n][3]); yv[n] = o[n] * gs[bj][n]; } }
                     if (OUT == 1) *(u32x4*)(xr + (size_t)(r0 + rl) * 1024 + colp + bj * HALF) = pair16(o[0], o[1]);
                     if (xa) *(u32x4*)(xa + (size_t)(r0 + rl) * 1024 + colp + bj * HALF) = pair16(yv[0], yv[1]); }
-                if (xa) { ssq += __shfl_xor(ssq, 16); ssq += __shfl_xor(ssq, 32); if (fq == 0) atomicAdd(rowss + r0 + rl, ssq); } }
+                if (xa) { ssq = xsum32(xsum16(ssq)); if (fq == 0) atomicAdd(rowss + r0 + rl, ssq); } }
     }
 };
 typedef _Float16 h2_t __attribute__((ext_vector_type(2)));
@@ -109,6 +104,13 @@
 struct EpiSwiglu {
     static constexpr bool PERM = true, AFTER_DRAIN = false;
     const float* cw; bf16_t* act; PG8_LAS float* edge; const float* rowss; const float* bias;
+    PG8_LAS float* sbr;
+    __device__ __forceinline__ float stash_load(const Unit& u, int tid) const {
+        int row0; if (u.pm < 16) row0 = u.pm * 256; else { const int b = (u.pm - 16) / 9, i = (u.pm - 16) % 9; row0 = 4096 + 2048 * b + 254 * i - 1; }
+        const int grp = u.pm < 16 ? 0 : 1 + (u.pm - 16) / 9;
+        return tid < 256 ? bias[(size_t)grp * 5632 + u.pn * BM + tid] : rowss[row0 + tid - 256];
+    }
+    __device__ __forceinline__ void stash_store(float v, int tid) const { sbr[tid] = v; }
     __device__ __forceinline__ void operator()(f32x4 (&acc)[2][2][4][2], const Unit& u, int wr, int wc, int fr_, int fq_) const {
         int fr = fr_, fq = fq_; asm volatile("" : "+v"(fr), "+v"(fq));
         int row0, vlo = 0, vhi = 256, olo = 0, ohi = 256;
@@ -122,12 +124,12 @@
 #pragma unroll
             for (int bj = 0; bj < 2; ++bj)
 #pragma unroll
-                for (int n = 0; n < 2; ++n) bv[bj][n] = *(const f32x4*)(bias + (size_t)grp * 5632 + u.pn * BM + bj * HALF + wc * 32 + 8 * fq + 4 * n);
+                for (int n = 0; n < 2; ++n) bv[bj][n] = *(const PG8_LAS f32x4*)(sbr + bj * HALF + wc * 32 + 8 * fq + 4 * n);
             if (!need_mask) {
 #pragma unroll
                 for (int ai = 0; ai < 2; ++ai)
 #pragma unroll
-                    for (int m = 0; m < 4; ++m) { const float rs = rsqrtf(rowss[row0 + ai * HALF + wr * 64 + m * 16 + fr] * (1.f / 1024.f) + 1e-6f);
+                    for (int m = 0; m < 4; ++m) { const float rs = __builtin_amdgcn_rsqf(sbr[256 + ai * HALF + wr * 64 + m * 16 + fr] * (1.f / 1024.f) + 1e-6f);
 #pragma unroll
                         for (int bj = 0; bj < 2; ++bj)
 #pragma unroll
@@ -137,7 +139,7 @@
                 for (int ai = 0; ai < 2; ++ai)
 #pragma unroll
                     for (int m = 0; m < 4; ++m) { const int rho = ai * HALF + wr * 64 + m * 16 + fr; const bool ok = rho >= vlo && rho < vhi;
-                        const float rs = rsqrtf(rowss[row0 + rho] * (1.f / 1024.f) + 1e-6f);
+                        const float rs = __builtin_amdgcn_rsqf(sbr[256 + rho] * (1.f / 1024.f) + 1e-6f);
 #pragma unroll
                         for (int bj = 0; bj < 2; ++bj)
 #pragma unroll
@@ -236,6 +238,7 @@
                 for (int n = 0; n < 2; ++n) acc[a][b][m][n] = (f32x4){0.f, 0.f, 0.f, 0.f};
     bf16x8 At[4][2], B0[2][2], B1[2][2];
     const char* cA = (const char*)g.A + (size_t)S.arow(cur.pm) * (size_t)K * 2; const char* cB = (const char*)g.Bt + (size_t)cur.pn * tstep;
+    E.stash_store(E.stash_load(cur, tid), tid);
     S.a_ready(cur);
     if constexpr (SP2) {
         PG8_STAGE(PG8_SB(0, 0), cB, voffB); PG8_STAGE(PG8_SB(0, 1), cB + hstep, voffB); PG8_STAGE(PG8_SA(0, 0), cA, voffA); PG8_STAGE(PG8_SA(0, 1), cA + hstep, voffA);
@@ -288,8 +291,10 @@
             }
         }
         if constexpr (ALIGN_EPI) { if (wr == 0) PG8_BAR; }
+        float stash_nx = 0.f; if (has_next) stash_nx = E.stash_load(nxt, tid);
         if constexpr (!Epi::AFTER_DRAIN) { E(acc, cur, wr, wc, fr, fq); S.done(cur); }
         if (!has_next) break;
+        E.stash_store(stash_nx, tid);
 #pragma unroll
         for (int a = 0; a < 2; ++a)
 #pragma unroll
@@ -513,20 +518,16 @@
 constexpr size_t WS_BG = 112 * MiB, WS_P = 120 * MiB, WS_Q = 160 * MiB, WS_K = 168 * MiB, WS_V = 177 * MiB, WS_A2 = 186 * MiB;
 constexpr size_t WS_XR = 202 * MiB;
 constexpr size_t OUT_NK = 8388608, OUT_NV = 12582912;
-constexpr int RING_BYTES = 147456, MISC_OFF = RING_BYTES, EDGE_OFF = RING_BYTES + 1024, LDS_BYTES = 159744;
+constexpr int RING_BYTES = 147456, MISC_OFF = RING_BYTES, EDGE_OFF = RING_BYTES + 1024, LDS_BYTES = 163840;
 constexpr int NWAVES = 8;
 
 __device__ __forceinline__ float bf2f(bf16_t v) { return __uint_as_float(((unsigned)v) << 16); }
 __device__ __forceinline__ unsigned f2bf(float f) { unsigned u = __float_as_uint(f); return (u + 0x7fffu + ((u >> 16) & 1u)) >> 16; }
-__device__ __forceinline__ unsigned pk2(float lo, float hi) { return f2bf(lo) | (f2bf(hi) << 16); }
+__device__ __forceinline__ unsigned pk2(float lo, float hi) { return pg8::cvt_pk_bf16(lo, hi); }
 __device__ __forceinline__ int grp_of(int r) { return r < NCTX ? 0 : 1 + ((r - NCTX) >> 11); }
 __device__ __forceinline__ int krow_of(int r) { return r < NCTX ? r : NCTX + ((r - NCTX) >> 11) * 2304 + 256 + ((r - NCTX) & 2047); }
 __device__ __forceinline__ float silu_f(float x) { return x / (1.f + expf(-x)); }
-__device__ __forceinline__ float wave_sum(float v) {
-#pragma unroll
-    for (int o = 1; o < 64; o <<= 1) v += __shfl_xor(v, o);
-    return v;
-}
+__device__ __forceinline__ float wave_sum(float v) { return pg8::xsum32(pg8::xsum16(pg8::rowsum16(v))); }
 __device__ __forceinline__ float wave_max(float v) {
 #pragma unroll
     for (int o = 1; o < 64; o <<= 1) v = fmaxf(v, __shfl_xor(v, o));
@@ -569,25 +570,32 @@
 namespace pg8 {
 template <int AI> struct EpiInProj {
     static constexpr bool PERM = false, AFTER_DRAIN = false;
-    struct Pre {}; __device__ __forceinline__ void pre(const Unit&, int, int, int, int, Pre&) const {}
+    struct Pre { f32x4 bv[2][2]; float rss[AI][4]; };
+    __device__ __forceinline__ void pre(const Unit& u, int wr, int wc, int fr, int fq, Pre& p) const {
+        const int r0 = u.pm * (AI * HALF), pn = u.pn; const bool ctx = r0 < 4096; const int seqb = ctx ? 0 : (r0 - 4096) >> 11;
+#pragma unroll
+        for (int bj = 0; bj < 2; ++bj)
+#pragma unroll
+            for (int n = 0; n < 2; ++n) p.bv[bj][n] = *(const f32x4*)(bias + (size_t)(ctx ? 0 : 1 + seqb) * 3072 + pn * BM + bj * HALF + wc * 32 + n * 16 + 4 * fq);
+#pragma unroll
+        for (int ai = 0; ai < AI; ++ai)
+#pragma unroll
+            for (int m = 0; m < 4; ++m) p.rss[ai][m] = rowss[r0 + ai * HALF + wr * 64 + m * 16 + fr];
+    }
     int l; const float* qg; const float* kg; const float* rope; bf16_t* Q; bf16_t* K; bf16_t* V; bf16_t* BG; bf16_t* P; float* out; unsigned* kmax; const float* rowss; const float* bias;
-    __device__ __forceinline__ void operator()(f32x4 (&acc)[AI][2][4][2], const Unit& u, int wr, int wc, int fr_, int fq_, const Pre&) const {
+    __device__ __forceinline__ void operator()(f32x4 (&acc)[AI][2][4][2], const Unit& u, int wr, int wc, int fr_, int fq_, const Pre& pre_) const {
         int fr = fr_, fq = fq_; asm volatile("" : "+v"(fr), "+v"(fq));
         const int r0 = u.pm * (AI * HALF), pn = u.pn; const bool ctx = r0 < 4096;
         const int seqb = ctx ? 0 : (r0 - 4096) >> 11;
-        { f32x4 bv[2][2];
-#pragma unroll
-          for (int bj = 0; bj < 2; ++bj)
-#pragma unroll
-              for (int n = 0; n < 2; ++n) bv[bj][n] = *(const f32x4*)(bias + (size_t)(ctx ? 0 : 1 + seqb) * 3072 + pn * BM + bj * HALF + wc * 32 + n * 16 + 4 * fq);
+        {
 #pragma unroll
           for (int ai = 0; ai < AI; ++ai)
 #pragma unroll
-              for (int m = 0; m < 4; ++m) { const float rs = rsqrtf(rowss[r0 + ai * HALF + wr * 64 + m * 16 + fr] * (1.f / 1024.f) + EPS);
+              for (int m = 0; m < 4; ++m) { const float rs = __builtin_amdgcn_rsqf(pre_.rss[ai][m] * (1.f / 1024.f) + EPS);
 #pragma unroll
                   for (int bj = 0; bj < 2; ++bj)
 #pragma unroll
-                      for (int n = 0; n < 2; ++n) acc[ai][bj][m][n] = acc[ai][bj][m][n] * rs + bv[bj][n]; } }
+                      for (int n = 0; n < 2; ++n) acc[ai][bj][m][n] = acc[ai][bj][m][n] * rs + pre_.bv[bj][n]; } }
         if (pn < 4) {
             const bool isk = pn >= 2; const float* gw = isk ? kg : qg;
             f32x4 g[2][2];
@@ -597,15 +605,6 @@
                 for (int n = 0; n < 2; ++n) g[bj][n] = *(const f32x4*)(gw + 32 * bj + 16 * n + 4 * fq);
             const int cb = 256 * (pn & 1) + 64 * wc + 4 * fq;
             float kmx = 0.f;
-            f32x4 rcs[AI][4][2][2];
-            if (!ctx) {
-#pragma unroll
-                for (int ai = 0; ai < AI; ++ai)
-#pragma unroll
-                    for (int m = 0; m < 4; ++m) { const int t = (r0 + ai * HALF + wr * 64 + m * 16 + fr - 4096) & 2047;
-#pragma unroll
-                        for (int bj = 0; bj < 2; ++bj) { const int pos = bj ? (t & 63) : (t >> 6);
-                            rcs[ai][m][bj][0] = *(const f32x4*)(rope + (pos * 16 + 4 * fq) * 2); rcs[ai][m][bj][1] = *(const f32x4*)(rope + (pos * 16 + 4 * fq) * 2 + 4); } } }
 #pragma unroll
             for (int ai = 0; ai < AI; ++ai)
 #pragma unroll
@@ -615,23 +614,23 @@
                     for (int bj = 0; bj < 2; ++bj)
 #pragma unroll
                         for (int n = 0; n < 2; ++n) { const f32x4 z = acc[ai][bj][m][n]; ss += (z[0] * z[0] + z[1] * z[1]) + (z[2] * z[2] + z[3] * z[3]); }
-                    ss += __shfl_xor(ss, 16); ss += __shfl_xor(ss, 32);
-                    const float rs = rsqrtf(ss * (1.f / 64.f) + EPS);
+                    ss = xsum32(xsum16(ss));
+                    const float rs = __builtin_amdgcn_rsqf(ss * (1.f / 64.f) + EPS) * (isk ? 1.f : 0.125f * 1.4426950408889634f);
                     f32x4 v[2][2]; float kss = 0.f;
 #pragma unroll
                     for (int bj = 0; bj < 2; ++bj)
 #pragma unroll
                         for (int n = 0; n < 2; ++n) { v[bj][n] = acc[ai][bj][m][n] * rs * g[bj][n]; const f32x4 q = v[bj][n]; kss += (q[0] * q[0] + q[1] * q[1]) + (q[2] * q[2] + q[3] * q[3]); }
-                    if (isk) { kss += __shfl_xor(kss, 16); kss += __shfl_xor(kss, 32); kmx = fmaxf(kmx, kss);
+                    if (isk) { kss = xsum32(xsum16(kss)); kmx = fmaxf(kmx, kss);
                         if (ctx) { float* nk = out + OUT_NK + ((size_t)((row >> 8) * 2 + l) * 256 + (row & 255)) * 512 + cb;
 #pragma unroll
                             for (int bj = 0; bj < 2; ++bj)
 #pragma unroll
                                 for (int n = 0; n < 2; ++n) __builtin_nontemporal_store(v[bj][n], (f32x4*)(nk + 32 * bj + 16 * n)); } }
-                    if (!ctx) {
-#pragma unroll
-                        for (int bj = 0; bj < 2; ++bj) {
-                            const f32x4 cs0 = rcs[ai][m][bj][0], cs1 = rcs[ai][m][bj][1];
+                    if (!ctx) { const int t = (row - 4096) & 2047;
+#pragma unroll
+                        for (int bj = 0; bj < 2; ++bj) { const int pos = bj ? (t & 63) : (t >> 6);
+                            const f32x4 cs0 = *(const f32x4*)(rope + (pos * 16 + 4 * fq) * 2), cs1 = *(const f32x4*)(rope + (pos * 16 + 4 * fq) * 2 + 4);
                             const float c[4] = {cs0[0], cs0[2], cs1[0], cs1[2]}, s[4] = {cs0[1], cs0[3], cs1[1], cs1[3]};
                             const f32x4 x1 = v[bj][0], x2 = v[bj][1];
 #pragma unroll
@@ -753,16 +752,19 @@
 #pragma unroll
             for (int j = 0; j < 4; ++j) t[g][j] = *(const f32x4*)(sh + (size_t)g * NMOD + 4 * j);
         float* dst = (up ? (float*)(ws + WS_BIAS2) + (size_t)l * 3 * DUP : (float*)(ws + WS_BIAS1) + (size_t)l * 3 * DIN) + (size_t)(lane < 3 ? lane : 0) * nrows;
+        typedef __bf16 bf2_t __attribute__((ext_vector_type(2)));
+        unsigned tp[3][8];
+#pragma unroll
+        for (int g = 0; g < 3; ++g)
+#pragma unroll
+            for (int j = 0; j < 4; ++j) { tp[g][2 * j] = pg8::cvt_pk_bf16(t[g][j][0], t[g][j][1]); tp[g][2 * j + 1] = pg8::cvt_pk_bf16(t[g][j][2], t[g][j][3]); }
 #pragma unroll
         for (int i = 0; i < CH; ++i) {
-            float wv[16];
-#pragma unroll
-            for (int j = 0; j < 4; ++j) { wv[2 * j] = __uint_as_float(w[i][0][j] << 16); wv[2 * j + 1] = __uint_as_float(w[i][0][j] & 0xffff0000u); wv[8 + 2 * j] = __uint_as_float(w[i][1][j] << 16); wv[8 + 2 * j + 1] = __uint_as_float(w[i][1][j] & 0xffff0000u); }
             float s3[3];
 #pragma unroll
             for (int g = 0; g < 3; ++g) { float acc = 0.f;
 #pragma unroll
-                for (int j = 0; j < 4; ++j) acc += t[g][j][0] * wv[4 * j] + t[g][j][1] * wv[4 * j + 1] + t[g][j][2] * wv[4 * j + 2] + t[g][j][3] * wv[4 * j + 3];
+                for (int m = 0; m < 8; ++m) acc = __builtin_amdgcn_fdot2_f32_bf16(__builtin_bit_cast(bf2_t, m < 4 ? w[i][0][m & 3] : w[i][1][m & 3]), __builtin_bit_cast(bf2_t, tp[g][m]), acc, false);
                 s3[g] = wave_sum(acc); }
             if (lane < 3 && q0 + i < nrows) dst[q0 + i] = lane == 0 ? s3[0] : (lane == 1 ? s3[1] : s3[2]);
         }
@@ -777,8 +779,9 @@
         for (int i = 0; i < 4; ++i) { const int r = rb + i * NGW < NTOK ? rb + i * NGW : rb;
             const float* x = r < NCTX ? a.in[0] + (size_t)r * D : a.in[1] + (size_t)(r - NCTX) * D;
             const float* sc = (const float*)(ws + WS_MOD) + (size_t)grp_of(r) * NMOD + D;
-#pragma unroll
-            for (int j = 0; j < 4; ++j) { v[i][j] = __builtin_nontemporal_load((const f32x4*)(x + 4 * lane + 256 * j)); mul[i][j] = *(const f32x4*)(sc + 4 * lane + 256 * j); } }
+            const bool same0 = i > 0 && grp_of(r) == grp_of(rb);
+#pragma unroll
+            for (int j = 0; j < 4; ++j) { v[i][j] = __builtin_nontemporal_load((const f32x4*)(x + 4 * lane + 256 * j)); if (same0) mul[i][j] = mul[0][j]; else mul[i][j] = *(const f32x4*)(sc + 4 * lane + 256 * j); } }
 #pragma unroll
         for (int i = 0; i < 4; ++i)
 #pragma unroll
@@ -839,7 +842,7 @@
             const float d = __uint_as_float((j & 1) ? (pd[k][j >> 1] & 0xffff0000u) : (pd[k][j >> 1] << 16)), b = __uint_as_float((j & 1) ? (bg[k][j >> 1] & 0xffff0000u) : (bg[k][j >> 1] << 16));
             y[j] = b * (w0[j] * u + w1[j] * c + w2[j] * d); ss += y[j] * y[j]; }
         ss = wave_sum(ss);
-        const float rs = rsqrtf(ss * (1.f / 512.f) + EPS);
+        const float rs = __builtin_amdgcn_rsqf(ss * (1.f / 512.f) + EPS);
         v4u o; o.x = pk2(y[0] * rs * g[0], y[1] * rs * g[1]); o.y = pk2(y[2] * rs * g[2], y[3] * rs * g[3]); o.z = pk2(y[4] * rs * g[4], y[5] * rs * g[5]); o.w = pk2(y[6] * rs * g[6], y[7] * rs * g[7]);
         *(v4u*)((bf16_t*)(ws + WS_A2) + (size_t)r * D + 512 + lane * 8) = o; }
 }
@@ -881,6 +884,7 @@
     LAS float* li_l = (LAS float*)(lds + LDS_WS + wave * 256);
     LAS float* lpart = (LAS float*)(lds + LDS_WS + 2048);
     LAS float* OT = (LAS float*)(lds + LDS_OT);
+    LAS float* OT1 = (LAS float*)(lds + 102400);
     LAS float* P1 = (LAS float*)(lds + LDS_P1);
     bf16x8 qr[4];
     const bf16_t* Qw = Qb + (size_t)(qg * 32 + r32) * 512 + s * 64 + hi * 8;
@@ -889,8 +893,9 @@
     for (int d0 = 0; d0 < 4; ++d0) { qr[d0] = *(const bf16x8*)(Qw + d0 * 16);
 #pragma unroll
         for (int j = 0; j < 8; ++j) { const float q = __uint_as_float(((unsigned)(unsigned short)qr[d0][j]) << 16); qss += q * q; } }
-    qss += __shfl_xor(qss, 32);
-    const float mC = -(sqrtf(qss * (s ? kmax2_1 : kmax2_0)) * 1.01f) * SC_C;
+    qss = pg8::xsum32(qss);
+    const float mC = -(sqrtf(qss * (s ? kmax2_1 : kmax2_0)) * 1.01f);
+    f32x16 negm; { _Pragma("unroll") for (int r = 0; r < 16; ++r) negm[r] = mC; }
     const int vb0 = (int)(unsigned)(size_t)(lds + LDS_V) + v_rd_base(lane) + kh * 16384;
     unsigned soff[8];
 #pragma unroll
@@ -914,7 +919,7 @@
       kad0 = rb + ((cs + 0 * 32) ^ sw); kad1 = rb + ((cs + 1 * 32) ^ sw); kad2 = rb + ((cs + 2 * 32) ^ sw); kad3 = rb + ((cs + 3 * 32) ^ sw); }
 #define KRD(dst, addr, OFF) asm volatile("ds_read_b128 %0, %1 offset:%2" : "=&v"(dst) : "v"(addr), "i"(OFF) : "memory")
 #define LWAIT(N) do { asm volatile("s_waitcnt lgkmcnt(%0)" :: "n"(N) : "memory"); SBAR(); } while (0)
-#define EXPP(P, r) do { P[r] = __builtin_amdgcn_exp2f(fmaf(P[r], SC_C, mC)); ps += P[r]; } while (0)
+#define EXPP(P, r) do { P[r] = __builtin_amdgcn_exp2f(P[r]); ps += P[r]; } while (0)
 #define VGRP(D0, H, G) do { G##a = tr_read<v_rd_off(D0, 2 * (H), 0)>(vb); G##b = tr_read<v_rd_off(D0, 2 * (H), 1)>(vb); G##c = tr_read<v_rd_off(D0, 2 * (H) + 1, 0)>(vb); G##d = tr_read<v_rd_off(D0, 2 * (H) + 1, 1)>(vb); } while (0)
 #define PK(L, H) (bf16x8){L[0], L[1], L[2], L[3], H[0], H[1], H[2], H[3]}
 #define PK4(P, BASE, OUT) do { unsigned a0 = cvtpk(P[BASE + 0], P[BASE + 1]), a1 = cvtpk(P[BASE + 2], P[BASE + 3]);   \
@@ -930,14 +935,14 @@
         KRD(kB0, kad0 + so, 8192); KRD(kB1, kad1 + so, 8192); KRD(kB2, kad2 + so, 8192); KRD(kB3, kad3 + so, 8192);
         VGRP(0, 0, g0);
         if (j + 1 < NS) STAGE(b ^ 1, (j + 1) * 128);
-        f32x16 p0 = {}, p1 = {};
+        f32x16 p0, p1;
         float ps = 0.f;
         SBAR();
-        LWAIT(11); MM(kA0, qr[0], p0); SBAR();
+        LWAIT(11); p0 = __builtin_amdgcn_mfma_f32_32x32x16_bf16(kA0, qr[0], negm, 0, 0, 0); SBAR();
         LWAIT(10); MM(kA1, qr[1], p0); SBAR();
         LWAIT(9);  MM(kA2, qr[2], p0); SBAR();
         LWAIT(8);  MM(kA3, qr[3], p0); SBAR();
-        LWAIT(7);  MM(kB0, qr[0], p1); SBAR();
+        LWAIT(7);  p1 = __builtin_amdgcn_mfma_f32_32x32x16_bf16(kB0, qr[0], negm, 0, 0, 0); SBAR();
         LWAIT(6);  MM(kB1, qr[1], p1); SBAR(); EXPP(p0, 0); EXPP(p0, 1); EXPP(p0, 2); EXPP(p0, 3); SBAR();
         LWAIT(5);  MM(kB2, qr[2], p1); SBAR(); EXPP(p0, 4); EXPP(p0, 5); EXPP(p0, 6); EXPP(p0, 7); SBAR();
         LWAIT(4);  MM(kB3, qr[3], p1); SBAR(); EXPP(p0, 8); EXPP(p0, 9); EXPP(p0, 10); EXPP(p0, 11); SBAR();
@@ -982,7 +987,7 @@
 #define SWRITE(x)
 #undef SLOAD
 #undef SWRITE
-    l += __shfl_xor(l, 32);
+    l = pg8::xsum32(l);
     const int pair = qg * 2 + s;
     if (kh == 1) {
 #pragma unroll
@@ -1001,25 +1006,18 @@
         asm volatile("s_waitcnt lgkmcnt(0)" ::: "memory");
         const float wgt = s ? lam : 1.f;
 #pragma unroll
-        for (int r = 0; r < 16; ++r) rli[r] = wgt / li_l[crow(r, hi)];
-        if (s == 1) {
-#pragma unroll
-            for (int r = 0; r < 16; ++r) { LAS float* row = OT + (qg * 32 + crow(r, hi)) * 128 + r32; row[0] = o0[r] * rli[r]; row[32] = o1[r] * rli[r]; row[64] = o2[r] * rli[r]; row[96] = o3[r] * rli[r]; }
-        }
-    }
-    __syncthreads();
-    if (kh == 0 && s == 0) {
-#pragma unroll
-        for (int r = 0; r < 16; ++r) { LAS float* row = OT + (qg * 32 + crow(r, hi)) * 128 + r32;
-            row[0] = o0[r] * rli[r] - row[0]; row[32] = o1[r] * rli[r] - row[32]; row[64] = o2[r] * rli[r] - row[64]; row[96] = o3[r] * rli[r] - row[96]; }
+        for (int r = 0; r < 16; ++r) rli[r] = wgt * __builtin_amdgcn_rcpf(li_l[crow(r, hi)]);
+        LAS float* OTs = s ? OT1 : OT;
+#pragma unroll
+        for (int r = 0; r < 16; ++r) { LAS float* row = OTs + (qg * 32 + crow(r, hi)) * 128 + r32; row[0] = o0[r] * rli[r]; row[32] = o1[r] * rli[r]; row[64] = o2[r] * rli[r]; row[96] = o3[r] * rli[r]; }
     }
     __syncthreads();
     const float g0 = subg[2 * lane], g1 = subg[2 * lane + 1];
 #pragma unroll
     for (int i = 0; i < 8; ++i) { const int row = wave * 8 + i;
-        const float x0 = OT[row * 128 + 2 * lane], x1 = OT[row * 128 + 2 * lane + 1];
+        const float x0 = OT[row * 128 + 2 * lane] - OT1[row * 128 + 2 * lane], x1 = OT[row * 128 + 2 * lane + 1] - OT1[row * 128 + 2 * lane + 1];
         const float ss = wave_sum(x0 * x0 + x1 * x1);
-        const float rs = rsqrtf(ss * (1.f / 128.f) + EPS) * (1.f - lam_init);
+        const float rs = __builtin_amdgcn_rsqf(ss * (1.f / 128.f) + EPS) * (1.f - lam_init);
         *(unsigned*)(A2o + (size_t)row * 1024 + 2 * lane) = pk2(x0 * rs * g0, x1 * rs * g1); }
     __syncthreads();
 }
@@ -1068,7 +1066,7 @@
     xcd_barrier(bar);
     { unsigned char* ws = a.ws_();
       pg8::Gemm g{(const bf16_t*)(ws + WS_XA), (const bf16_t*)(ws + WS_WUP) + (size_t)l * DUP * D, 34 * 256, DUP, D}; pg8::OrderUp S; S.init(34 * 256, DUP, G, bx);
-      pg8::EpiSwiglu E{a.in[22] + (size_t)l * 3 * DUP, (bf16_t*)(ws + WS_ACT), (LAS float*)(lds + EDGE_OFF), (const float*)(ws + WS_ROWSS) + (size_t)(l * 2 + 1) * RS_STRIDE, (const float*)(ws + WS_BIAS2) + (size_t)l * 3 * DUP};
+      pg8::EpiSwiglu E{a.in[22] + (size_t)l * 3 * DUP, (bf16_t*)(ws + WS_ACT), (LAS float*)(lds + EDGE_OFF), (const float*)(ws + WS_ROWSS) + (size_t)(l * 2 + 1) * RS_STRIDE, (const float*)(ws + WS_BIAS2) + (size_t)l * 3 * DUP, (LAS float*)(lds + EDGE_OFF + 8192)};
       pg8::gemm_phase<pg8::EpiSwiglu, pg8::OrderUp, true, true>(lds, g, S, E);
     }
     xcd_barrier(bar);
```

Result: faster. 673.1 us, median of 2 (-2.5%).
